# Kernel tuning notes

Hardware: AMD Instinct MI355X
Metric: run time of the kernel (lower is better)

Reference implementation:

```python
"""Hybrid YOCO-style decoder trunk: DEPTH//2 self-decoder layers with dilated sliding-window attention (LongNet mixture of dilations, ALiBi), then DEPTH - DEPTH//2 cross-decoder layers with multi-head latent attention (DeepSeek-V3 MLA) that all read ONE latent K/V computed from the residual stream after the last self-decoder layer. Every layer is a Conformer-style macaron: x += 1/2 SwiGLU(norm x); x += mixer(norm x); x += 1/2 SwiGLU(norm x). All mixing is causal.
Input x: (BATCH, SEQ, D_MODEL) float32. Output: (BATCH, SEQ, D_MODEL).
"""
import jax, jax.numpy as jnp
from jax import lax
import numpy as np

D_MODEL = 2048
BATCH = 1
SEQ = 8192
DEPTH = 4

N_A_LAYERS = DEPTH // 2
N_B_LAYERS = DEPTH - N_A_LAYERS
EPS = 1e-6
D_FF = ((8 * D_MODEL // 3 + 255) // 256) * 256
HEAD_DIM_A = 128
N_HEADS_A = D_MODEL // HEAD_DIM_A
DILATED_BRANCHES = ((128, 1), (512, 4), (2048, 16))
N_HEADS_B = D_MODEL // 128
QK_NOPE_DIM = 128
QK_ROPE_DIM = 64
V_HEAD_DIM = 128
KV_LORA_RANK = D_MODEL // 4
Q_LORA_RANK = D_MODEL // 4
ROPE_THETA = 10000.0
Q_BLOCK = 128


def rms_norm(x, g):
    xf = x.astype(jnp.float32)
    y = xf * lax.rsqrt(jnp.mean(xf * xf, axis=-1, keepdims=True) + EPS)
    return (y * g.astype(jnp.float32)).astype(x.dtype)


def swiglu(h, w_gate, w_up, w_down):
    return (jax.nn.silu(h @ w_gate) * (h @ w_up)) @ w_down


def alibi_slopes(n_heads):
    return jnp.asarray(2.0 ** (-8.0 * (np.arange(n_heads) + 1) / n_heads), dtype=jnp.float32)


def rope_tables(seq):
    inv = 1.0 / (ROPE_THETA ** (jnp.arange(0, QK_ROPE_DIM, 2, dtype=jnp.float32) / QK_ROPE_DIM))
    ang = jnp.arange(seq, dtype=jnp.float32)[:, None] * inv[None, :]
    return jnp.cos(ang), jnp.sin(ang)


def apply_rope(t, cos, sin):
    tf = t.astype(jnp.float32)
    t1, t2 = jnp.split(tf, 2, axis=-1)
    return jnp.concatenate([t1 * cos - t2 * sin, t1 * sin + t2 * cos], axis=-1).astype(t.dtype)


def dilated_branch(q, k, v, window, dilation, slopes):
    """Causal dilated window: query t attends keys t, t-d, ..., t-window.
    q,k,v: (B,S,H,Dh). Returns normalised output (B,S,H,Dh) and log-denominator (B,S,H)."""
    B, S, H, Dh = q.shape
    n = window // dilation
    span = n * dilation
    Sp = -(-S // span) * span
    nb = Sp // span

    def to_blocks(t):
        t = jnp.pad(t, ((0, 0), (0, Sp - S), (0, 0), (0, 0)))
        t = t.reshape(B, Sp // dilation, dilation, H, Dh).transpose(0, 2, 1, 3, 4)
        return t.reshape(B, dilation, nb, n, H, Dh)

    def with_prev(t):
        prev = jnp.pad(t[:, :, :-1], ((0, 0), (0, 0), (1, 0), (0, 0), (0, 0), (0, 0)))
        return jnp.concatenate([prev, t], axis=3)

    qb = to_blocks(q)
    kw = with_prev(to_blocks(k))
    vw = with_prev(to_blocks(v))
    s = jnp.einsum('brcihd,brcjhd->brchij', qb, kw, preferred_element_type=jnp.float32) * (Dh ** -0.5)
    i = jnp.arange(n)[:, None]
    j = jnp.arange(2 * n)[None, :]
    steps = n + i - j
    band = (steps >= 0) & (steps <= n)
    valid = band[None] & ((jnp.arange(nb)[:, None, None] > 0) | (j >= n)[None])
    bias = -slopes[:, None, None] * (dilation * steps).astype(jnp.float32)[None]
    s = jnp.where(valid[None, None, :, None], s + bias[None, None, None], -jnp.inf)
    m = jnp.max(s, axis=-1, keepdims=True)
    p = jnp.exp(s - m)
    l = jnp.sum(p, axis=-1, keepdims=True)
    o = jnp.einsum('brchij,brcjhd->brcihd', (p / l).astype(v.dtype), vw)
    lse = (m + jnp.log(l))[..., 0]
    o = o.reshape(B, dilation, Sp // dilation, H, Dh).transpose(0, 2, 1, 3, 4).reshape(B, Sp, H, Dh)[:, :S]
    lse = lse.transpose(0, 1, 2, 4, 3).reshape(B, dilation, Sp // dilation, H)
    lse = lse.transpose(0, 2, 1, 3).reshape(B, Sp, H)[:, :S]
    return o, lse


def dilated_attention(h, w_qkv, w_o, slopes):
    B, S, _ = h.shape
    qkv = (h @ w_qkv).reshape(B, S, 3, N_HEADS_A, HEAD_DIM_A)
    q, k, v = qkv[:, :, 0], qkv[:, :, 1], qkv[:, :, 2]
    outs, lses = [], []
    for window, dilation in DILATED_BRANCHES:
        o, lse = dilated_branch(q, k, v, window, dilation, slopes)
        outs.append(o)
        lses.append(lse)
    wts = jax.nn.softmax(jnp.stack(lses, axis=0), axis=0)
    o = jnp.einsum('gbsh,gbshd->bshd', wts.astype(q.dtype), jnp.stack(outs, axis=0))
    return o.reshape(B, S, N_HEADS_A * HEAD_DIM_A) @ w_o


def mla_shared_kv(x, kv_norm, b_wdkv, b_ckv_norm, b_wkr, b_wuk, b_wuv, cos, sin):
    h = rms_norm(x, kv_norm)
    c_kv = rms_norm(h @ b_wdkv, b_ckv_norm)
    k_nope = jnp.einsum('bsc,chd->bshd', c_kv, b_wuk)
    v = jnp.einsum('bsc,chd->bshd', c_kv, b_wuv)
    k_rope = apply_rope(h @ b_wkr, cos, sin)
    return k_nope, k_rope, v


def mla_attention(h, k_nope, k_rope, v, w_dq, cq_norm, w_uq, w_o, cos, sin):
    B, S, _ = h.shape
    c_q = rms_norm(h @ w_dq, cq_norm)
    q = jnp.einsum('bsc,chd->bshd', c_q, w_uq)
    q_nope = q[..., :QK_NOPE_DIM]
    q_rope = apply_rope(q[..., QK_NOPE_DIM:], cos[:, None, :], sin[:, None, :])
    nb = S // Q_BLOCK
    qn_b = q_nope.reshape(B, nb, Q_BLOCK, N_HEADS_B, QK_NOPE_DIM).transpose(1, 0, 2, 3, 4)
    qr_b = q_rope.reshape(B, nb, Q_BLOCK, N_HEADS_B, QK_ROPE_DIM).transpose(1, 0, 2, 3, 4)
    starts = jnp.arange(nb, dtype=jnp.int32) * Q_BLOCK
    scale = (QK_NOPE_DIM + QK_ROPE_DIM) ** -0.5
    kpos = jnp.arange(S, dtype=jnp.int32)

    def attend(args):
        qn, qr, start = args
        s = (jnp.einsum('bihd,bjhd->bhij', qn, k_nope, preferred_element_type=jnp.float32)
             + jnp.einsum('bihr,bjr->bhij', qr, k_rope, preferred_element_type=jnp.float32)) * scale
        qpos = start + jnp.arange(Q_BLOCK, dtype=jnp.int32)
        s = jnp.where(kpos[None, :] <= qpos[:, None], s, -jnp.inf)
        p = jax.nn.softmax(s, axis=-1)
        return jnp.einsum('bhij,bjhd->bihd', p.astype(v.dtype), v)

    o = lax.map(attend, (qn_b, qr_b, starts))
    o = o.transpose(1, 0, 2, 3, 4).reshape(B, S, N_HEADS_B * V_HEAD_DIM)
    return o @ w_o


def setup_inputs(seed: int = 0) -> dict:
    key = jax.random.key(seed)
    ks = jax.random.split(key, 24)
    f32 = jnp.float32

    def w(k, shape, fan_in):
        return jax.random.normal(k, shape, f32) * (fan_in ** -0.5)

    def gain(k, shape):
        return 1.0 + 0.01 * jax.random.normal(k, shape, f32)

    D, F = D_MODEL, D_FF
    return {
        "x": jax.random.normal(ks[0], (BATCH, SEQ, D), f32),
        "ffn_norm1": gain(ks[1], (DEPTH, D)),
        "ffn1_wg": w(ks[2], (DEPTH, D, F), D),
        "ffn1_wu": w(ks[3], (DEPTH, D, F), D),
        "ffn1_wd": w(ks[4], (DEPTH, F, D), F),
        "mix_norm": gain(ks[5], (DEPTH, D)),
        "ffn_norm2": gain(ks[6], (DEPTH, D)),
        "ffn2_wg": w(ks[7], (DEPTH, D, F), D),
        "ffn2_wu": w(ks[8], (DEPTH, D, F), D),
        "ffn2_wd": w(ks[9], (DEPTH, F, D), F),
        "a_wqkv": w(ks[10], (N_A_LAYERS, D, 3 * N_HEADS_A * HEAD_DIM_A), D),
        "a_wo": w(ks[11], (N_A_LAYERS, N_HEADS_A * HEAD_DIM_A, D), N_HEADS_A * HEAD_DIM_A),
        "kv_norm": gain(ks[12], (D,)),
        "b_wdkv": w(ks[13], (D, KV_LORA_RANK), D),
        "b_ckv_norm": gain(ks[14], (KV_LORA_RANK,)),
        "b_wkr": w(ks[15], (D, QK_ROPE_DIM), D),
        "b_wuk": w(ks[16], (KV_LORA_RANK, N_HEADS_B, QK_NOPE_DIM), KV_LORA_RANK),
        "b_wuv": w(ks[17], (KV_LORA_RANK, N_HEADS_B, V_HEAD_DIM), KV_LORA_RANK),
        "b_wdq": w(ks[18], (N_B_LAYERS, D, Q_LORA_RANK), D),
        "b_cq_norm": gain(ks[19], (N_B_LAYERS, Q_LORA_RANK)),
        "b_wuq": w(ks[20], (N_B_LAYERS, Q_LORA_RANK, N_HEADS_B, QK_NOPE_DIM + QK_ROPE_DIM), Q_LORA_RANK),
        "b_wo": w(ks[21], (N_B_LAYERS, N_HEADS_B * V_HEAD_DIM, D), N_HEADS_B * V_HEAD_DIM),
        "final_norm": gain(ks[22], (D,)),
    }


def reference(x, ffn_norm1, ffn1_wg, ffn1_wu, ffn1_wd, mix_norm, ffn_norm2, ffn2_wg, ffn2_wu, ffn2_wd,
              a_wqkv, a_wo, kv_norm, b_wdkv, b_ckv_norm, b_wkr, b_wuk, b_wuv,
              b_wdq, b_cq_norm, b_wuq, b_wo, final_norm):
    S = x.shape[1]
    slopes = alibi_slopes(N_HEADS_A)
    cos, sin = rope_tables(S)
    k_nope = k_rope = v_shared = None
    for layer in range(DEPTH):
        if layer == N_A_LAYERS:
            k_nope, k_rope, v_shared = mla_shared_kv(x, kv_norm, b_wdkv, b_ckv_norm, b_wkr, b_wuk, b_wuv, cos, sin)
        x = x + 0.5 * swiglu(rms_norm(x, ffn_norm1[layer]), ffn1_wg[layer], ffn1_wu[layer], ffn1_wd[layer])
        h = rms_norm(x, mix_norm[layer])
        if layer < N_A_LAYERS:
            x = x + dilated_attention(h, a_wqkv[layer], a_wo[layer], slopes)
        else:
            jb = layer - N_A_LAYERS
            x = x + mla_attention(h, k_nope, k_rope, v_shared, b_wdq[jb], b_cq_norm[jb], b_wuq[jb], b_wo[jb], cos, sin)
        x = x + 0.5 * swiglu(rms_norm(x, ffn_norm2[layer]), ffn2_wg[layer], ffn2_wu[layer], ffn2_wd[layer])
    return rms_norm(x, final_norm)
```

## Files before the change

### kernel.hip

```cpp
#include <hip/hip_runtime.h>
#include <cstdio>
#include <cstdint>

#ifndef MK_PER_PHASE
#define MK_PER_PHASE 0
#endif

namespace pg8 {
#define PG8_LAS __attribute__((address_space(3)))
typedef unsigned short bf16_t;
typedef short bf16x8 __attribute__((ext_vector_type(8)));
typedef float f32x4 __attribute__((ext_vector_type(4)));
typedef float f32x2 __attribute__((ext_vector_type(2)));
typedef unsigned u32x4 __attribute__((ext_vector_type(4)));
constexpr int BM = 256, BK = 64, HALF = 128, HTB = HALF * BK * 2  , STAGE_BYTES = 8 * HTB, NXCD = 8, WGM = 8;

__host__ __device__ __forceinline__ int lds_byte(int r, int c) { const int st = (r >> 4) * 2 + (c >> 5), rr = r & 15, cc = c & 31, ob = rr * 64 + cc * 2; return st * 1024 + (ob ^ (((ob >> 9) & 1) << 5)); }
__host__ __device__ __forceinline__ void stage_rc(int b, int& R, int& C) { const int st = b / 1024, sb = b % 1024, swz = sb ^ (((sb >> 9) & 1) << 5); R = (st >> 1) * 16 + swz / 64; C = (st & 1) * 32 + (swz % 64) / 2; }
__host__ __device__ __forceinline__ int perm32(int rho) { const int n = rho >> 4, i = rho & 15; return 8 * (i >> 2) + 4 * n + (i & 3); }

struct Unit { int pm, pn, ks; };
struct Gemm { const bf16_t* A; const bf16_t* Bt; int lda, ldb, K; };

struct StaticOrder {
    int nM, nN, nS, nwg, G, c;
    __host__ __device__ void init(int M, int N, int nS_, int G_, int c_) { nM = M / BM; nN = N / BM; nS = nS_; nwg = nM * nN * nS; G = G_; c = c_; }
    __host__ __device__ bool next(int i, Unit& u) const {
        const long L = (long)i * G + c; if (L >= nwg) return false;
        int wgid = (int)L; { const int q = nwg / NXCD, r = nwg % NXCD, xcd = wgid % NXCD, off = wgid / NXCD; wgid = (xcd < r ? xcd * (q + 1) : r * (q + 1) + (xcd - r) * q) + off; }
        const int nNN = nN * nS, nig = WGM * nNN, gid = wgid / nig, fm = gid * WGM, gsz = (nM - fm) < WGM ? (nM - fm) : WGM;
        u.pm = fm + ((wgid % nig) % gsz); const int pq = (wgid % nig) / gsz; u.pn = pq % nN; u.ks = pq / nN; return true;
    }
    __device__ __forceinline__ void a_ready(const Unit&) const {}
    __device__ __forceinline__ void done(const Unit&) const {}
};

__device__ __forceinline__ unsigned cvt_pk_bf16(float lo, float hi) { unsigned r; asm volatile("v_cvt_pk_bf16_f32 %0, %1, %2" : "=v"(r) : "v"(lo), "v"(hi)); return r; }

__device__ __forceinline__ int opaque_tid() { int t; asm volatile("v_mov_b32 %0, %1" : "=v"(t) : "v"(threadIdx.x)); return t; }
struct EpiBf16 {
    static constexpr bool PERM = true, AFTER_DRAIN = false;
    bf16_t* O; int ldc;
    __device__ __forceinline__ void operator()(const f32x4 (&acc)[2][2][4][2], const Unit& u, int wr, int wc, int fr, int fq) const {
        const int row0 = u.pm * BM + wr * 64 + fr, col0 = u.pn * BM + wc * 32 + 8 * fq;
#pragma unroll
        for (int ai = 0; ai < 2; ++ai)
#pragma unroll
            for (int m = 0; m < 4; ++m) { bf16_t* rowp = O + (size_t)(row0 + ai * HALF + m * 16) * ldc + col0;
#pragma unroll
                for (int bj = 0; bj < 2; ++bj) { const f32x4 v0 = acc[ai][bj][m][0], v1 = acc[ai][bj][m][1];
                    u32x4 w; w.x = cvt_pk_bf16(v0[0], v0[1]); w.y = cvt_pk_bf16(v0[2], v0[3]); w.z = cvt_pk_bf16(v1[0], v1[1]); w.w = cvt_pk_bf16(v1[2], v1[3]);
                    *(u32x4*)(rowp + bj * HALF) = w; } }
    }
};
struct EpiSwiGLU {
    static constexpr bool PERM = true, AFTER_DRAIN = false;
    bf16_t* O; int ldc;
    __device__ __forceinline__ void operator()(const f32x4 (&acc)[2][2][4][2], const Unit& u, int wr, int wc, int fr, int fq) const {
        const int row0 = u.pm * BM + wr * 64 + fr, col0 = u.pn * HALF + wc * 32 + 8 * fq;
#pragma unroll
        for (int ai = 0; ai < 2; ++ai)
#pragma unroll
            for (int m = 0; m < 4; ++m) { bf16_t* rowp = O + (size_t)(row0 + ai * HALF + m * 16) * ldc + col0;
                float r[8];
#pragma unroll
                for (int n = 0; n < 2; ++n)
#pragma unroll
                    for (int e = 0; e < 4; ++e) { const float gv = acc[ai][0][m][n][e], uv = acc[ai][1][m][n][e];
                        const float sg = gv * __builtin_amdgcn_rcpf(1.0f + __builtin_amdgcn_exp2f(-1.4426950408889634f * gv));
                        r[n * 4 + e] = sg * uv; }
                u32x4 w; w.x = cvt_pk_bf16(r[0], r[1]); w.y = cvt_pk_bf16(r[2], r[3]); w.z = cvt_pk_bf16(r[4], r[5]); w.w = cvt_pk_bf16(r[6], r[7]);
                *(u32x4*)rowp = w; }
    }
};
struct EpiResid {
    static constexpr bool PERM = false, AFTER_DRAIN = false;
    const float* base; float* out; int ldc; float scale;
    __device__ __forceinline__ void operator()(const f32x4 (&acc)[2][2][4][2], const Unit& u, int wr, int wc, int fr, int fq) const {
        const int row0 = u.pm * BM + wr * 64 + fr, col0 = u.pn * BM + wc * 32 + 4 * fq;
#pragma unroll
        for (int ai = 0; ai < 2; ++ai)
#pragma unroll
            for (int m = 0; m < 4; ++m) { const size_t off = (size_t)(row0 + ai * HALF + m * 16) * ldc + col0;
                f32x4 b[2][2];
#pragma unroll
                for (int bj = 0; bj < 2; ++bj)
#pragma unroll
                    for (int n = 0; n < 2; ++n) b[bj][n] = *(const f32x4*)(base + off + bj * HALF + n * 16);
#pragma unroll
                for (int bj = 0; bj < 2; ++bj)
#pragma unroll
                    for (int n = 0; n < 2; ++n) *(f32x4*)(out + off + bj * HALF + n * 16) = b[bj][n] + acc[ai][bj][m][n] * scale;
            }
    }
};
struct EpiF32 {
    static constexpr bool PERM = false, AFTER_DRAIN = false;
    float* O; int ldc; size_t slice;
    __device__ __forceinline__ void operator()(const f32x4 (&acc)[2][2][4][2], const Unit& u, int wr, int wc, int fr, int fq) const {
        const int row0 = u.pm * BM + wr * 64 + fr, col0 = u.pn * BM + wc * 32 + 4 * fq; float* Ob = O + (size_t)u.ks * slice;
#pragma unroll
        for (int ai = 0; ai < 2; ++ai)
#pragma unroll
            for (int m = 0; m < 4; ++m) { const size_t off = (size_t)(row0 + ai * HALF + m * 16) * ldc + col0;
#pragma unroll
                for (int bj = 0; bj < 2; ++bj)
#pragma unroll
                    for (int n = 0; n < 2; ++n) *(f32x4*)(Ob + off + bj * HALF + n * 16) = acc[ai][bj][m][n];
            }
    }
};

template <class Epi, class Sched, bool ALIGN_EPI = false, bool SP2 = false>
__device__ __forceinline__ void gemm_phase(PG8_LAS unsigned char* lds, const Gemm g, const Sched& S, const Epi& E) {
    const int tid = opaque_tid(), wid = __builtin_amdgcn_readfirstlane(tid >> 6), lane = tid & 63, wr = wid >> 2, wc = wid & 3, fr = lane & 15, fq = lane >> 4;
    const int K = g.K, nt = K / BK;
#define PG8_UA(u) ((const char*)g.A + ((size_t)(u).pm * BM * g.lda + (size_t)(u).ks * K) * 2)
#define PG8_UB(u) ((const char*)g.Bt + ((size_t)(u).pn * BM * g.ldb + (size_t)(u).ks * K) * 2)
    unsigned voffA[2], voffB[2];
#pragma unroll
    for (int i = 0; i < 2; ++i) { int R, C; stage_rc(tid * 16 + i * 8192, R, C); const int Rb = Epi::PERM ? ((R & ~31) + perm32(R & 31)) : R;
        voffA[i] = (unsigned)(R * g.lda + C) * 2u; voffB[i] = (unsigned)(Rb * g.ldb + C) * 2u; }
    const size_t kstep = (size_t)(BK * 2);
    const size_t hstepA = (size_t)HALF * g.lda * 2, hstepB = (size_t)HALF * g.ldb * 2;
    const unsigned ldsw = (unsigned)wid * 1024u;
    const int aoff = lds_byte(wr * 64 + fr, fq * 8), boff = lds_byte(wc * 32 + fr, fq * 8);
#define PG8_SA(b, h) (((b) * 2 + (h)) * HTB)
#define PG8_SB(b, h) ((4 + (b) * 2 + (h)) * HTB)
#define PG8_STAGE(bufoff, gbase, voff) do { _Pragma("unroll") for (int _i = 0; _i < 2; ++_i) \
        __builtin_amdgcn_global_load_lds((const unsigned*)((const char*)(gbase) + (voff)[_i]), (PG8_LAS unsigned*)(lds + (bufoff) + ldsw + _i * 8192), 16, 0, 0); } while (0)
#define PG8_LDA(dst, b, h) do { _Pragma("unroll") for (int m = 0; m < 4; ++m) _Pragma("unroll") for (int k = 0; k < 2; ++k) dst[m][k] = *(const PG8_LAS bf16x8*)(lds + PG8_SA(b, h) + aoff + m * 2048 + k * 1024); } while (0)
#define PG8_LDB(dst, b, h) do { _Pragma("unroll") for (int n = 0; n < 2; ++n) _Pragma("unroll") for (int k = 0; k < 2; ++k) dst[n][k] = *(const PG8_LAS bf16x8*)(lds + PG8_SB(b, h) + boff + n * 2048 + k * 1024); } while (0)
#define PG8_MMA(ai, bj, At, Bt) do { __builtin_amdgcn_s_setprio(1); _Pragma("unroll") for (int m = 0; m < 4; ++m) _Pragma("unroll") for (int n = 0; n < 2; ++n) _Pragma("unroll") for (int k = 0; k < 2; ++k) \
        acc[ai][bj][m][n] = __builtin_amdgcn_mfma_f32_16x16x32_bf16(Bt[n][k], At[m][k], acc[ai][bj][m][n], 0, 0, 0); __builtin_amdgcn_s_setprio(0); } while (0)
#define PG8_WAIT_V(n) asm volatile("s_waitcnt vmcnt(" #n ")" ::: "memory")
#define PG8_WAIT_L(n) asm volatile("s_waitcnt lgkmcnt(" #n ")" ::: "memory")
#define PG8_BAR __builtin_amdgcn_s_barrier()
#define PG8_SCHED __builtin_amdgcn_sched_barrier(0)
    Unit cur, nxt; int ui = 0;
    if (!S.next(0, cur)) return;
    f32x4 acc[2][2][4][2];
#pragma unroll
    for (int a = 0; a < 2; ++a)
#pragma unroll
        for (int b = 0; b < 2; ++b)
#pragma unroll
            for (int m = 0; m < 4; ++m)
#pragma unroll
                for (int n = 0; n < 2; ++n) acc[a][b][m][n] = (f32x4){0.f, 0.f, 0.f, 0.f};
    bf16x8 At[4][2], B0[2][2], B1[2][2];
    const char* cA = PG8_UA(cur); const char* cB = PG8_UB(cur);
    S.a_ready(cur);
    if constexpr (SP2) {
        PG8_STAGE(PG8_SB(0, 0), cB, voffB); PG8_STAGE(PG8_SB(0, 1), cB + hstepB, voffB); PG8_STAGE(PG8_SA(0, 0), cA, voffA); PG8_STAGE(PG8_SA(0, 1), cA + hstepA, voffA);
        if (wr == 1) PG8_BAR;
        PG8_WAIT_V(2); PG8_BAR;
        PG8_STAGE(PG8_SB(1, 0), cB + kstep, voffB); PG8_STAGE(PG8_SA(1, 0), cA + kstep, voffA); PG8_STAGE(PG8_SB(1, 1), cB + hstepB + kstep, voffB);
        PG8_WAIT_V(6); PG8_BAR;
    } else {
        PG8_STAGE(PG8_SB(0, 0), cB, voffB); PG8_STAGE(PG8_SA(0, 0), cA, voffA); PG8_STAGE(PG8_SB(0, 1), cB + hstepB, voffB); PG8_STAGE(PG8_SA(0, 1), cA + hstepA, voffA);
        if (wr == 1) PG8_BAR;
        PG8_WAIT_V(4); PG8_BAR;
        PG8_STAGE(PG8_SB(1, 0), cB + kstep, voffB); PG8_STAGE(PG8_SA(1, 0), cA + kstep, voffA); PG8_STAGE(PG8_SB(1, 1), cB + hstepB + kstep, voffB);
        PG8_WAIT_V(6); PG8_BAR;
    }
    for (;;) {
        const bool has_next = S.next(ui + 1, nxt);
        const char* nA = has_next ? PG8_UA(nxt) : cA; const char* nB = has_next ? PG8_UB(nxt) : cB;
        for (int t = 0; t < nt; t += 2) {
            const bool last = (t == nt - 2);
            const char* a1 = cA + (size_t)(t + 1) * kstep;
            const char* a2 = last ? nA : cA + (size_t)(t + 2) * kstep; const char* b2 = last ? nB : cB + (size_t)(t + 2) * kstep;
            const char* a3 = a2 + kstep; const char* b3 = b2 + kstep;
            if (last && has_next) S.a_ready(nxt);
            if constexpr (SP2) {
            PG8_LDB(B0, 0, 0); PG8_LDB(B1, 0, 1); PG8_SCHED; PG8_LDA(At, 0, 0); PG8_STAGE(PG8_SA(1, 1), a1 + hstepA, voffA);
            PG8_WAIT_V(8); PG8_WAIT_L(0); PG8_BAR; PG8_MMA(0, 0, At, B0); PG8_MMA(0, 1, At, B1); PG8_BAR; PG8_SCHED;
            PG8_LDA(At, 0, 1); PG8_STAGE(PG8_SB(0, 0), b2, voffB); PG8_STAGE(PG8_SB(0, 1), b2 + hstepB, voffB); PG8_STAGE(PG8_SA(0, 0), a2, voffA);
            PG8_WAIT_V(8); PG8_WAIT_L(0); PG8_BAR; PG8_MMA(1, 0, At, B0); PG8_MMA(1, 1, At, B1); PG8_BAR; PG8_SCHED;
            PG8_LDB(B0, 1, 0); PG8_LDB(B1, 1, 1); PG8_SCHED; PG8_LDA(At, 1, 0); PG8_STAGE(PG8_SA(0, 1), a2 + hstepA, voffA);
            PG8_WAIT_V(8); PG8_WAIT_L(0); PG8_BAR; PG8_MMA(0, 0, At, B0); PG8_MMA(0, 1, At, B1); PG8_BAR; PG8_SCHED;
            PG8_LDA(At, 1, 1); PG8_STAGE(PG8_SB(1, 0), b3, voffB); PG8_STAGE(PG8_SB(1, 1), b3 + hstepB, voffB); PG8_STAGE(PG8_SA(1, 0), a3, voffA);
            PG8_WAIT_V(8); PG8_WAIT_L(0); PG8_BAR; PG8_MMA(1, 0, At, B0); PG8_MMA(1, 1, At, B1); PG8_BAR; PG8_SCHED;
            } else {
            PG8_LDB(B0, 0, 0); PG8_SCHED; PG8_LDA(At, 0, 0); PG8_STAGE(PG8_SA(1, 1), a1 + hstepA, voffA);
            PG8_WAIT_L(8); PG8_BAR; PG8_WAIT_L(0); PG8_MMA(0, 0, At, B0); PG8_BAR; PG8_SCHED;
            PG8_LDB(B1, 0, 1); PG8_STAGE(PG8_SB(0, 0), b2, voffB);
            PG8_BAR; PG8_WAIT_L(0); PG8_MMA(0, 1, At, B1); PG8_BAR;
            PG8_LDA(At, 0, 1); PG8_STAGE(PG8_SA(0, 0), a2, voffA);
            PG8_BAR; PG8_WAIT_L(0); PG8_MMA(1, 0, At, B0); PG8_BAR; PG8_SCHED;
            PG8_STAGE(PG8_SB(0, 1), b2 + hstepB, voffB);
            PG8_WAIT_V(6); PG8_BAR; PG8_MMA(1, 1, At, B1); PG8_BAR;
            PG8_LDB(B0, 1, 0); PG8_SCHED; PG8_LDA(At, 1, 0); PG8_STAGE(PG8_SA(0, 1), a2 + hstepA, voffA);
            PG8_WAIT_L(8); PG8_BAR; PG8_WAIT_L(0); PG8_MMA(0, 0, At, B0); PG8_BAR; PG8_SCHED;
            PG8_LDB(B1, 1, 1); PG8_STAGE(PG8_SB(1, 0), b3, voffB);
            PG8_BAR; PG8_WAIT_L(0); PG8_MMA(0, 1, At, B1); PG8_BAR;
            PG8_LDA(At, 1, 1); PG8_STAGE(PG8_SA(1, 0), a3, voffA);
            PG8_BAR; PG8_WAIT_L(0); PG8_MMA(1, 0, At, B0); PG8_BAR; PG8_SCHED;
            PG8_STAGE(PG8_SB(1, 1), b3 + hstepB, voffB);
            PG8_WAIT_V(6); PG8_BAR; PG8_MMA(1, 1, At, B1); PG8_BAR;
            }
        }
        if constexpr (ALIGN_EPI) { if (wr == 0) PG8_BAR; }
        if constexpr (!Epi::AFTER_DRAIN) { E(acc, cur, wr, wc, fr, fq); S.done(cur); }
        if (!has_next) break;
#pragma unroll
        for (int a = 0; a < 2; ++a)
#pragma unroll
            for (int b = 0; b < 2; ++b)
#pragma unroll
                for (int m = 0; m < 4; ++m)
#pragma unroll
                    for (int n = 0; n < 2; ++n) acc[a][b][m][n] = (f32x4){0.f, 0.f, 0.f, 0.f};
        cur = nxt; cA = nA; cB = nB; ++ui;
        if constexpr (ALIGN_EPI) { if (wr == 1) PG8_BAR; }
    }
    PG8_WAIT_V(0);
    if constexpr (!ALIGN_EPI) { if (wr == 0) PG8_BAR; }
    PG8_BAR;
    if constexpr (Epi::AFTER_DRAIN) { E.fused(acc, cur, wr, wc, fr, fq, lds, wid, lane); S.done(cur); }
#undef PG8_UA
#undef PG8_UB
#undef PG8_SA
#undef PG8_SB
#undef PG8_STAGE
#undef PG8_LDA
#undef PG8_LDB
#undef PG8_MMA
#undef PG8_WAIT_V
#undef PG8_WAIT_L
#undef PG8_BAR
#undef PG8_SCHED
}
}

#define LAS __attribute__((address_space(3)))
#define GAS __attribute__((address_space(1)))
#define XB_TMO      128
#define XB_XCNT(j)  (256  + 64 * (j))
#define XB_XSUB(j)  (1280 + 64 * (j))
#define XB_XGEN(j)  (2304 + 64 * (j))
#define XB_TOP      3328
#define XB_TOPGEN   3392
#define XCD_BAR_WORDS 3456
#define XB_SPIN_CAP (1u << 18)

__device__ __forceinline__ unsigned xb_ld(unsigned* p)              { return __hip_atomic_load(p, __ATOMIC_RELAXED, __HIP_MEMORY_SCOPE_AGENT); }
__device__ __forceinline__ unsigned xb_add(unsigned* p, unsigned v) { return __hip_atomic_fetch_add(p, v, __ATOMIC_RELAXED, __HIP_MEMORY_SCOPE_AGENT); }
__device__ __forceinline__ unsigned xb_xcc_id() { return (unsigned)__builtin_amdgcn_s_getreg((3 << 11) | 20) & 0xFu; }
#define XB_SPIN(cond, bar) do { unsigned _sp = 0; while (cond) { __builtin_amdgcn_s_sleep(1); \
    if ((++_sp & 255u) == 0u) { if (xb_ld(&(bar)[XB_TMO])) break; if (_sp > XB_SPIN_CAP) { atomicAdd(&(bar)[XB_TMO], 1u); break; } } } } while (0)

struct XcdBarrier {
    unsigned* bar; unsigned x;
    volatile LAS unsigned* st;
};

__device__ __forceinline__ XcdBarrier xcd_barrier_post(unsigned* bar, volatile LAS unsigned* st) {
    XcdBarrier b; b.bar = bar; b.x = xb_xcc_id(); b.st = st;
    if (threadIdx.x == 0) (void)xb_add(&bar[XB_XCNT(b.x)], 1u);
    return b;
}
__device__ __forceinline__ void xcd_barrier_complete(unsigned* bar, unsigned x, unsigned& nloc, unsigned& nx) {
    const unsigned G = gridDim.x * gridDim.y * gridDim.z;
    unsigned sum, cnt, mine, sp = 0u;
    for (;;) {
        sum = 0u; cnt = 0u; mine = 0u;
#pragma unroll
        for (unsigned j = 0; j < 16; ++j) { const unsigned c = xb_ld(&bar[XB_XCNT(j)]); sum += c; cnt += (c > 0u) ? 1u : 0u; mine = (j == x) ? c : mine; }
        if (sum == G) break;
        __builtin_amdgcn_s_sleep(1);
        if ((++sp & 255u) == 0u) { if (xb_ld(&bar[XB_TMO])) break; if (sp > XB_SPIN_CAP) { atomicAdd(&bar[XB_TMO], 1u); break; } }
    }
    nloc = mine > 0u ? mine : 1u; nx = cnt > 0u ? cnt : 1u;
}

__device__ __forceinline__ void xcd_barrier(const XcdBarrier& b) {
    asm volatile("s_waitcnt vmcnt(0)" ::: "memory");
    __syncthreads();
    if (threadIdx.x == 0) {
        unsigned* bar = b.bar;
        __builtin_amdgcn_s_waitcnt(0);
        unsigned nloc = b.st[0], nx = b.st[1];
        if (nloc == 0u) { xcd_barrier_complete(bar, b.x, nloc, nx); b.st[0] = nloc; b.st[1] = nx; }
        const unsigned old = xb_add(&bar[XB_XSUB(b.x)], 1u);
        const unsigned gen = old / nloc;
        if (old + 1u == (gen + 1u) * nloc) {
            __builtin_amdgcn_fence(__ATOMIC_RELEASE, "agent");
            asm volatile("s_waitcnt vmcnt(0)" ::: "memory");
            const unsigned og = xb_add(&bar[XB_TOP], 1u);
            const unsigned tg = og / nx;
            if (og + 1u == (tg + 1u) * nx) xb_add(&bar[XB_TOPGEN], 1u);
            else XB_SPIN(xb_ld(&bar[XB_TOPGEN]) == tg, bar);
            __builtin_amdgcn_fence(__ATOMIC_ACQUIRE, "agent");
            xb_add(&bar[XB_XGEN(b.x)], 1u);
            asm volatile("s_waitcnt vmcnt(0)" ::: "memory");
        } else {
            XB_SPIN(xb_ld(&bar[XB_XGEN(b.x)]) == gen, bar);
            __builtin_amdgcn_fence(__ATOMIC_ACQUIRE, "agent");
            asm volatile("s_waitcnt vmcnt(0)" ::: "memory");
        }
    }
    __syncthreads();
}

namespace fa {
typedef short bf16x8 __attribute__((ext_vector_type(8)));
typedef short s16x4 __attribute__((ext_vector_type(4)));
typedef float f32x16 __attribute__((ext_vector_type(16)));
typedef unsigned short bf16;
constexpr int SHM_V = 16384;
constexpr int V_OFF = 0;
constexpr int K_OFF = 2 * SHM_V;
constexpr int SCR_OFF = K_OFF + 2 * 24576;
constexpr float THR = 8.f;

__device__ __forceinline__ int v_rd_base(int lane) { return ((lane & 3) << 3) | (((lane >> 2) & 3) << 6) | (((lane >> 4) & 1) << 5) | (((lane >> 5) & 1) << 8); }
constexpr int v_rd_off(int d0, int ks, int half) { return d0 * 512 + ks * 4096 + half * 2048; }
__device__ __forceinline__ int crow(int r, int hi) { return (r & 3) + 8 * (r >> 2) + 4 * hi; }
__device__ __forceinline__ unsigned cvtpk(float lo, float hi) { unsigned r; asm volatile("v_cvt_pk_bf16_f32 %0, %1, %2" : "=v"(r) : "v"(lo), "v"(hi)); return r; }

template <int DQK>
__device__ __forceinline__ void qkt(f32x16& p0, f32x16& p1, const LAS unsigned char* kbuf, int r32, int hi, const bf16x8* qr) {
    p0 = f32x16{}; p1 = f32x16{};
    if constexpr (DQK == 192) {
        const int x = (r32 >> 1) & 7; const LAS unsigned char* kb[4];
#pragma unroll
        for (int e = 0; e < 4; ++e) kb[e] = kbuf + r32 * 384 + (((2 * e + hi) ^ x) << 4);
#pragma unroll
        for (int d0 = 0; d0 < 12; ++d0) { const LAS unsigned char* a = kb[d0 & 3] + (d0 >> 2) * 128;
            const bf16x8 b0 = *(const LAS bf16x8*)a, b1 = *(const LAS bf16x8*)(a + 32 * 384);
            p0 = __builtin_amdgcn_mfma_f32_32x32x16_bf16(b0, qr[d0], p0, 0, 0, 0);
            p1 = __builtin_amdgcn_mfma_f32_32x32x16_bf16(b1, qr[d0], p1, 0, 0, 0); }
    } else {
        const int x = r32 & 7; const LAS unsigned char* kb[4];
#pragma unroll
        for (int e = 0; e < 4; ++e) kb[e] = kbuf + r32 * 256 + (((2 * e + hi) ^ x) << 4);
#pragma unroll
        for (int d0 = 0; d0 < 8; ++d0) { const LAS unsigned char* a = kb[d0 & 3] + (d0 >> 2) * 128;
            const bf16x8 b0 = *(const LAS bf16x8*)a, b1 = *(const LAS bf16x8*)(a + 32 * 256);
            p0 = __builtin_amdgcn_mfma_f32_32x32x16_bf16(b0, qr[d0], p0, 0, 0, 0);
            p1 = __builtin_amdgcn_mfma_f32_32x32x16_bf16(b1, qr[d0], p1, 0, 0, 0); }
    }
}
__device__ __forceinline__ void pv_tile(f32x16* o, unsigned vb0, bf16x8 pa0, bf16x8 pa1, bf16x8 pa2, bf16x8 pa3) {
#define TRRD(dst, off) asm volatile("ds_read_b64_tr_b16 %0, %1 offset:%2" : "=&v"(dst) : "v"(vb0), "i"(off) : "memory")
#define PV_D0(d0) do { s16x4 l0, l1, l2, l3, h0, h1, h2, h3; constexpr int b_ = v_rd_off(d0, 0, 0); \
        TRRD(l0, b_); TRRD(h0, b_ + 2048); TRRD(l1, b_ + 4096); TRRD(h1, b_ + 6144); TRRD(l2, b_ + 8192); TRRD(h2, b_ + 10240); TRRD(l3, b_ + 12288); TRRD(h3, b_ + 14336); \
        asm volatile("s_waitcnt lgkmcnt(0)" ::: "memory"); __builtin_amdgcn_sched_barrier(0); \
        o[d0] = __builtin_amdgcn_mfma_f32_32x32x16_bf16(pa0, (bf16x8){l0[0], l0[1], l0[2], l0[3], h0[0], h0[1], h0[2], h0[3]}, o[d0], 0, 0, 0);   \
        o[d0] = __builtin_amdgcn_mfma_f32_32x32x16_bf16(pa1, (bf16x8){l1[0], l1[1], l1[2], l1[3], h1[0], h1[1], h1[2], h1[3]}, o[d0], 0, 0, 0);   \
        o[d0] = __builtin_amdgcn_mfma_f32_32x32x16_bf16(pa2, (bf16x8){l2[0], l2[1], l2[2], l2[3], h2[0], h2[1], h2[2], h2[3]}, o[d0], 0, 0, 0);   \
        o[d0] = __builtin_amdgcn_mfma_f32_32x32x16_bf16(pa3, (bf16x8){l3[0], l3[1], l3[2], l3[3], h3[0], h3[1], h3[2], h3[3]}, o[d0], 0, 0, 0); } while (0)
    PV_D0(0); PV_D0(1); PV_D0(2); PV_D0(3);
#undef PV_D0
#undef TRRD
}

struct UnitArgs {
    const bf16* Q; size_t qs;
    const bf16* K; size_t ks;
    const bf16* Kr; size_t krs;
    const bf16* V; size_t vs;
    bf16* O; size_t os;
    float* lse; size_t ls;
    int q0;
    int W;
    float scale;
    float bias;
};

template <int DQK, bool ALIBI>
__device__ __forceinline__ void attn_unit(LAS unsigned char* lds, const UnitArgs& u) {
    constexpr int KROW = DQK * 2, SHM_K = 64 * KROW, NKP = SHM_K / 8192, CPR = DQK / 8;
    const int tid = pg8::opaque_tid(), wid = __builtin_amdgcn_readfirstlane(tid >> 6), lane = tid & 63, r32 = lane & 31, hi = lane >> 5;
    const int W = u.W, q0 = u.q0;
    const int lowk = q0 - W + 1, j_lo = lowk > 0 ? lowk / 64 : 0, j_hi = (q0 + 255) / 64 + 1, NT = j_hi - j_lo;
    const int qlo = q0 + wid * 32;
    const float C2 = 1.4426950408889634f * u.scale;
    bf16x8 qr[DQK / 16];
    { const bf16* qp = u.Q + (size_t)(qlo + r32) * u.qs + hi * 8;
#pragma unroll
      for (int d0 = 0; d0 < DQK / 16; ++d0) qr[d0] = *(const bf16x8*)(qp + d0 * 16); }
    const char* ksrc[NKP]; size_t kstep[NKP]; const char* vsrc[2];
#pragma unroll
    for (int i = 0; i < NKP; ++i) { const int L = (wid * NKP + i) * 64 + lane, row = L / CPR, cs = L % CPR;
        const int chunk = (DQK == 192) ? (cs ^ ((row >> 1) & 7)) : (cs ^ (row & 7));
        if (DQK == 192 && chunk >= 16) { ksrc[i] = (const char*)(u.Kr + (size_t)(j_lo * 64 + row) * u.krs + (chunk - 16) * 8); kstep[i] = 64 * u.krs * 2; }
        else { ksrc[i] = (const char*)(u.K + (size_t)(j_lo * 64 + row) * u.ks + chunk * 8); kstep[i] = 64 * u.ks * 2; } }
#pragma unroll
    for (int i = 0; i < 2; ++i) { const int L = (wid * 2 + i) * 64 + lane, sub = L >> 5, rem = L & 31, kk = (sub >> 2) * 8 + (rem >> 2);
        const int k = (kk & ~0xC) | ((kk & 4) << 1) | ((kk & 8) >> 1), c = (sub & 3) * 32 + (rem & 3) * 8;
        vsrc[i] = (const char*)(u.V + (size_t)(j_lo * 64 + k) * u.vs + c); }
    const size_t vstep = 64 * u.vs * 2;
#define FA_ISSUE(buf) do { \
        _Pragma("unroll") for (int i_ = 0; i_ < NKP; ++i_) { __builtin_amdgcn_global_load_lds((const unsigned*)ksrc[i_], (LAS unsigned*)(lds + K_OFF + (buf) * SHM_K + (wid * NKP + i_) * 1024), 16, 0, 0); ksrc[i_] += kstep[i_]; } \
        _Pragma("unroll") for (int i_ = 0; i_ < 2; ++i_) { __builtin_amdgcn_global_load_lds((const unsigned*)vsrc[i_], (LAS unsigned*)(lds + V_OFF + (buf) * SHM_V + (wid * 2 + i_) * 1024), 16, 0, 0); vsrc[i_] += vstep; } } while (0)
    LAS float* scr = (LAS float*)(lds + SCR_OFF) + wid * 64; LAS float* li_l = scr; LAS float* al_l = scr + 32;
    const unsigned vbase = (unsigned)(size_t)(lds + V_OFF) + (unsigned)v_rd_base(lane);
    float m_reg = -1e30f, l_reg = 0.f; f32x16 o[4] = {};
    FA_ISSUE(0);
    for (int t = 0; t < NT; ++t) {
        asm volatile("s_waitcnt vmcnt(0)" ::: "memory"); __builtin_amdgcn_s_barrier(); asm volatile("" ::: "memory");
        const int b = t & 1;
        if (t + 1 < NT) FA_ISSUE(b ^ 1);
        const int kb = (j_lo + t) * 64;
        const bool act = (kb <= qlo + 31) && (kb + 63 >= qlo - W + 1);
        if (act) {
            f32x16 p0, p1;
            qkt<DQK>(p0, p1, lds + K_OFF + b * SHM_K, r32, hi, qr);
            const int dq = qlo + r32 - kb - 4 * hi;
            if (ALIBI) { const float dqf = (float)dq, nb = -u.bias;
#pragma unroll
                for (int r = 0; r < 16; ++r) { const float c = (float)((r & 3) + 8 * (r >> 2));
                    p0[r] = fmaf(nb, dqf - c, p0[r]); p1[r] = fmaf(nb, dqf - c - 32.f, p1[r]); } }
            if (kb + 63 > qlo || kb <= qlo + 31 - W) { const float NEG = -__builtin_inff();
#pragma unroll
                for (int r = 0; r < 16; ++r) { const int c = (r & 3) + 8 * (r >> 2);
                    if ((unsigned)(dq - c) >= (unsigned)W) p0[r] = NEG;
                    if ((unsigned)(dq - c - 32) >= (unsigned)W) p1[r] = NEG; } }
            float pmax = p0[0];
#pragma unroll
            for (int r = 1; r < 16; ++r) pmax = fmaxf(pmax, p0[r]);
#pragma unroll
            for (int r = 0; r < 16; ++r) pmax = fmaxf(pmax, p1[r]);
            { auto rr = __builtin_amdgcn_permlane32_swap(__float_as_uint(pmax), __float_as_uint(pmax), false, false);
              pmax = fmaxf(__uint_as_float(rr[0]), __uint_as_float(rr[1])); }
            float mn, alpha;
            if (__builtin_expect(__all((pmax - m_reg) * u.scale <= THR), 1)) { mn = m_reg; alpha = 1.f; }
            else { mn = fmaxf(m_reg, pmax); alpha = __builtin_amdgcn_exp2f((m_reg - mn) * C2); m_reg = mn; }
            const float mnL = -mn * C2;
#pragma unroll
            for (int r = 0; r < 16; ++r) { p0[r] = __builtin_amdgcn_exp2f(fmaf(p0[r], C2, mnL)); p1[r] = __builtin_amdgcn_exp2f(fmaf(p1[r], C2, mnL)); }
            float ps = 0.f;
#pragma unroll
            for (int r = 0; r < 16; ++r) ps += p0[r];
#pragma unroll
            for (int r = 0; r < 16; ++r) ps += p1[r];
            { auto rr = __builtin_amdgcn_permlane32_swap(__float_as_uint(ps), __float_as_uint(ps), false, false);
              ps = __uint_as_float(rr[0]) + __uint_as_float(rr[1]); }
            l_reg = l_reg * alpha + ps;
            bf16x8 pa0, pa1, pa2, pa3;
#define PK4(P, B_, OUT) do { unsigned a0 = cvtpk(P[B_+0], P[B_+1]), a1 = cvtpk(P[B_+2], P[B_+3]);                          \
        unsigned b0 = cvtpk(P[B_+4], P[B_+5]), b1 = cvtpk(P[B_+6], P[B_+7]);                                             \
        auto r0 = __builtin_amdgcn_permlane32_swap(a0, b0, false, false); auto r1 = __builtin_amdgcn_permlane32_swap(a1, b1, false, false); \
        pg8::u32x4 w = {r0[0], r1[0], r0[1], r1[1]}; OUT = __builtin_bit_cast(bf16x8, w); } while (0)
            PK4(p0, 0, pa0); PK4(p0, 8, pa1); PK4(p1, 0, pa2); PK4(p1, 8, pa3);
#undef PK4
            if (__any(alpha < 1.f)) { if (hi == 0) al_l[r32] = alpha; asm volatile("s_waitcnt lgkmcnt(0)" ::: "memory");
#pragma unroll
                for (int r = 0; r < 16; ++r) { const float a = al_l[crow(r, hi)];
#pragma unroll
                    for (int d_ = 0; d_ < 4; ++d_) o[d_][r] *= a; }
                asm volatile("s_waitcnt lgkmcnt(0)" ::: "memory"); }
            pv_tile(o, vbase + b * SHM_V, pa0, pa1, pa2, pa3);
        }
    }
#undef FA_ISSUE
    if (hi == 0) li_l[r32] = l_reg; asm volatile("s_waitcnt lgkmcnt(0)" ::: "memory");
    bf16* Ow = u.O + (size_t)qlo * u.os;
#pragma unroll
    for (int r = 0; r < 16; ++r) { const int orow = crow(r, hi); const float rl = __builtin_amdgcn_rcpf(li_l[orow]);
#pragma unroll
        for (int d0 = 0; d0 < 4; ++d0) { const float v = o[d0][r] * rl; const float vn = __shfl_xor(v, 1);
            if ((r32 & 1) == 0) *(unsigned*)(Ow + (size_t)orow * u.os + d0 * 32 + r32) = cvtpk(v, vn); } }
    if (u.lse != nullptr && hi == 0) u.lse[(size_t)(qlo + r32) * u.ls] = m_reg * u.scale + __logf(l_reg);
    asm volatile("s_waitcnt lgkmcnt(0)" ::: "memory"); __builtin_amdgcn_s_barrier(); asm volatile("" ::: "memory");
}
}

constexpr int SEQ = 8192, DM = 2048, FF = 5632, NHEAD = 16, HD = 128;
constexpr int NQKV = 3 * DM, NUP = 2 * FF;
constexpr int KVR = 512, NKV1 = 768  , NUKV = 4096, QLR = 512, NQ = NHEAD * 192;
constexpr float EPS = 1e-6f;

constexpr size_t MiB = 1u << 20;
constexpr size_t WS_CTL = 0, CTL_ZERO_BYTES = 1 * MiB;
constexpr size_t WS_ROPE = 1 * MiB;
constexpr size_t WS_W = 4 * MiB;
constexpr size_t WGU_B = (size_t)NUP * DM * 2, WD_B = (size_t)DM * FF * 2, WFFN_B = WGU_B + WD_B;
constexpr size_t WS_WA = WS_W + 8 * WFFN_B, WA_B = 32 * MiB;
constexpr size_t WS_WKV = WS_WA + 2 * WA_B;
constexpr size_t WS_WB = WS_WKV + 8 * MiB, WB_B = 16 * MiB;
constexpr size_t WS_HB = WS_WB + 2 * WB_B;
constexpr size_t WS_ACT = WS_HB + 32 * MiB;
constexpr size_t WS_QKV = WS_ACT + 88 * MiB;
constexpr size_t WS_AO = WS_QKV + 96 * MiB;
constexpr size_t WS_KV = WS_AO + 32 * MiB;
constexpr size_t WS_KR = WS_KV + 64 * MiB;
constexpr size_t WS_CB = WS_KR + 1 * MiB;
constexpr size_t WS_OG = WS_CB + 8 * MiB;
constexpr size_t WS_LSE = WS_OG + 96 * MiB;
constexpr size_t WS_END = WS_LSE + 2 * MiB;
static_assert(WGU_B == 44 * MiB && WD_B == 22 * MiB, "weight sizes");
constexpr int CW_TMO = 0, CW_BAR = 4096;

constexpr int RING_OFF = 0, RING_BYTES = 131072;
constexpr int LDSCTL_OFF = RING_BYTES, MISC_OFF = LDSCTL_OFF + 320;
constexpr int LDS_BYTES = 147456;
constexpr int NWAVES = 8;

typedef unsigned short bf16;
typedef unsigned v4u __attribute__((ext_vector_type(4)));
typedef unsigned v2u __attribute__((ext_vector_type(2)));
typedef float f32x4 __attribute__((ext_vector_type(4)));
typedef float f32x2 __attribute__((ext_vector_type(2)));
#define LDS_WAIT() asm volatile("s_waitcnt lgkmcnt(0)" ::: "memory")
#define VM_WAIT() asm volatile("s_waitcnt vmcnt(0)" ::: "memory")
__device__ __forceinline__ unsigned f2bf(float f) { unsigned u = __builtin_bit_cast(unsigned, f); return (u + 0x7fffu + ((u >> 16) & 1u)) >> 16; }
__device__ __forceinline__ unsigned pk2(float lo, float hi) { return f2bf(lo) | (f2bf(hi) << 16); }
__device__ __forceinline__ float bflo(unsigned u) { return __builtin_bit_cast(float, u << 16); }
__device__ __forceinline__ float bfhi(unsigned u) { return __builtin_bit_cast(float, u & 0xffff0000u); }
__device__ __forceinline__ float wave_sum(float v) {
#pragma unroll
    for (int o = 1; o < 64; o <<= 1) v += __shfl_xor(v, o);
    return v;
}

struct Frame { LAS unsigned char* lds; unsigned* ctl; int tid, lane, wave, G, gw, NGW; };

__device__ __forceinline__ void tr_item(const float* W, int ldw, bf16* WT, int K, int drow0, int k0, int n0, LAS float* scr, int lane) {
#pragma unroll 8
    for (int i = 0; i < 32; ++i) { const int kk = 2 * i + (lane >> 5); scr[kk * 33 + (lane & 31)] = W[(size_t)(k0 + kk) * ldw + n0 + (lane & 31)]; }
    LDS_WAIT(); asm volatile("" ::: "memory");
    const int c = lane & 7;
#pragma unroll
    for (int j = 0; j < 4; ++j) { const int n = (lane >> 3) + 8 * j; const LAS float* s = scr + (8 * c) * 33 + n;
        v4u o; o.x = pk2(s[0 * 33], s[1 * 33]); o.y = pk2(s[2 * 33], s[3 * 33]); o.z = pk2(s[4 * 33], s[5 * 33]); o.w = pk2(s[6 * 33], s[7 * 33]);
        *(v4u*)(WT + (size_t)(drow0 + n) * K + k0 + 8 * c) = o; }
    LDS_WAIT(); asm volatile("" ::: "memory");
}
__device__ __forceinline__ void tr_mat(const float* W, int K, int N, bf16* WT, int rowoff, int mode, int r, LAS float* scr, int lane) {
    const int nbk = N / 32, kb = r / nbk, nb = r % nbk, n0 = nb * 32;
    const int drow0 = rowoff + (mode ? ((n0 >> 7) * 256 + (n0 & 127)) : n0);
    tr_item(W, N, WT, K, drow0, kb * 64, n0, scr, lane);
}

struct Args { const float* in[23]; float* out; unsigned char* ws; int ph_lo, ph_hi; };

__device__ __forceinline__ void p0_prologue(const Frame& F, const Args& a) {
    LAS float* scr = (LAS float*)(F.lds + RING_OFF + F.wave * 16384);
    unsigned char* ws = a.ws;
    constexpr int I_FFN1 = (DM / 64) * (FF / 32);
    constexpr int I_FFN = 3 * I_FFN1;
    constexpr int I_QKV = (DM / 64) * (NQKV / 32), I_O = (DM / 64) * (DM / 32), I_A = I_QKV + I_O;
    constexpr int I_DKV = (DM / 64) * (KVR / 32), I_KR = (DM / 64) * (64 / 32), I_UK = (KVR / 64) * (DM / 32), I_KV = I_DKV + I_KR + 2 * I_UK;
    constexpr int I_DQ = (DM / 64) * (QLR / 32), I_UQ = (QLR / 64) * (NQ / 32), I_B = I_DQ + I_UQ + I_O;
    constexpr int NITEMS = 8 * I_FFN + 2 * I_A + I_KV + 2 * I_B;
    for (int it = F.gw; it < NITEMS; it += F.NGW) {
        int r = it;
        if (r < 8 * I_FFN) { const int s = r / I_FFN; r -= s * I_FFN; const int layer = s >> 1, which = s & 1;
            bf16* wgu = (bf16*)(ws + WS_W + (size_t)s * WFFN_B); bf16* wd = (bf16*)(ws + WS_W + (size_t)s * WFFN_B + WGU_B);
            if (r < I_FFN1) { tr_mat(a.in[which ? 7 : 2] + (size_t)layer * DM * FF, DM, FF, wgu, 0, 1, r, scr, F.lane); continue; } r -= I_FFN1;
            if (r < I_FFN1) { tr_mat(a.in[which ? 8 : 3] + (size_t)layer * DM * FF, DM, FF, wgu, 128, 1, r, scr, F.lane); continue; } r -= I_FFN1;
            tr_mat(a.in[which ? 9 : 4] + (size_t)layer * FF * DM, FF, DM, wd, 0, 0, r, scr, F.lane); continue; }
        r -= 8 * I_FFN;
        if (r < 2 * I_A) { const int l = r / I_A; r -= l * I_A;
            bf16* wqkv = (bf16*)(ws + WS_WA + (size_t)l * WA_B); bf16* wo = (bf16*)(ws + WS_WA + (size_t)l * WA_B + 24 * MiB);
            if (r < I_QKV) { tr_mat(a.in[10] + (size_t)l * DM * NQKV, DM, NQKV, wqkv, 0, 0, r, scr, F.lane); continue; } r -= I_QKV;
            tr_mat(a.in[11] + (size_t)l * DM * DM, DM, DM, wo, 0, 0, r, scr, F.lane); continue; }
        r -= 2 * I_A;
        if (r < I_KV) { bf16* wdkv = (bf16*)(ws + WS_WKV); bf16* wukv = (bf16*)(ws + WS_WKV + 3 * MiB);
            if (r < I_DKV) { tr_mat(a.in[13], DM, KVR, wdkv, 0, 0, r, scr, F.lane); continue; } r -= I_DKV;
            if (r < I_KR) { tr_mat(a.in[15], DM, 64, wdkv, KVR, 0, r, scr, F.lane); continue; } r -= I_KR;
            if (r < I_UK) { tr_mat(a.in[16], KVR, DM, wukv, 0, 0, r, scr, F.lane); continue; } r -= I_UK;
            tr_mat(a.in[17], KVR, DM, wukv, DM, 0, r, scr, F.lane); continue; }
        r -= I_KV;
        { const int l = r / I_B; r -= l * I_B;
            bf16* wdq = (bf16*)(ws + WS_WB + (size_t)l * WB_B); bf16* wuq = (bf16*)(ws + WS_WB + (size_t)l * WB_B + 2 * MiB); bf16* wo = (bf16*)(ws + WS_WB + (size_t)l * WB_B + 8 * MiB);
            if (r < I_DQ) { tr_mat(a.in[18] + (size_t)l * DM * QLR, DM, QLR, wdq, 0, 0, r, scr, F.lane); continue; } r -= I_DQ;
            if (r < I_UQ) { tr_mat(a.in[20] + (size_t)l * QLR * NQ, QLR, NQ, wuq, 0, 0, r, scr, F.lane); continue; } r -= I_UQ;
            tr_mat(a.in[21] + (size_t)l * DM * DM, DM, DM, wo, 0, 0, r, scr, F.lane); }
    }
    const int gt = blockIdx.x * (NWAVES * 64) + F.tid, NGT = F.G * NWAVES * 64;
    { v4u* z = (v4u*)(ws + WS_WKV + (size_t)576 * DM * 2); const v4u zero = {0u, 0u, 0u, 0u};
      for (int i = gt; i < (NKV1 - 576) * DM * 2 / 16; i += NGT) z[i] = zero; }
    { f32x2* tab = (f32x2*)(ws + WS_ROPE);
      for (int i = gt; i < SEQ * 32; i += NGT) { const int pos = i >> 5, j = i & 31;
          const float inv = 1.0f / exp2f((float)j * (13.287712379549449f / 32.0f));
          const float ang = (float)pos * inv;
          double t = (double)ang * 0.15915494309189535; t -= floor(t); const float tf = (float)t;
          f32x2 cs; cs.x = __builtin_amdgcn_cosf(tf); cs.y = __builtin_amdgcn_sinf(tf); tab[i] = cs; } }
}

__device__ __forceinline__ void norm_rows_bf16(const Frame& F, const float* x, const float* gain, bf16* out) {
    for (int m = F.gw; m < SEQ; m += F.NGW) {
        const f32x4* xr = (const f32x4*)(x + (size_t)m * DM) + F.lane; const f32x4* g4 = (const f32x4*)gain + F.lane;
        f32x4 v[8]; float s = 0.f;
#pragma unroll
        for (int j = 0; j < 8; ++j) { v[j] = xr[64 * j]; s += (v[j].x * v[j].x + v[j].y * v[j].y) + (v[j].z * v[j].z + v[j].w * v[j].w); }
        const float rstd = 1.0f / sqrtf(wave_sum(s) * (1.0f / DM) + EPS);
        v2u* o = (v2u*)(out + (size_t)m * DM) + F.lane;
#pragma unroll
        for (int j = 0; j < 8; ++j) { const f32x4 g = g4[64 * j]; v2u w; w.x = pk2(v[j].x * rstd * g.x, v[j].y * rstd * g.y); w.y = pk2(v[j].z * rstd * g.z, v[j].w * rstd * g.w); o[64 * j] = w; }
    }
}
__device__ __forceinline__ void norm_rows_f32(const Frame& F, const float* x, const float* gain, float* out) {
    for (int m = F.gw; m < SEQ; m += F.NGW) {
        const f32x4* xr = (const f32x4*)(x + (size_t)m * DM) + F.lane; const f32x4* g4 = (const f32x4*)gain + F.lane;
        f32x4 v[8]; float s = 0.f;
#pragma unroll
        for (int j = 0; j < 8; ++j) { v[j] = xr[64 * j]; s += (v[j].x * v[j].x + v[j].y * v[j].y) + (v[j].z * v[j].z + v[j].w * v[j].w); }
        const float rstd = 1.0f / sqrtf(wave_sum(s) * (1.0f / DM) + EPS);
        f32x4* o = (f32x4*)(out + (size_t)m * DM) + F.lane;
#pragma unroll
        for (int j = 0; j < 8; ++j) { const f32x4 g = g4[64 * j]; o[64 * j] = v[j] * rstd * g; }
    }
}
template <int NS, int LD, bool KR>
__device__ __forceinline__ void latent_post(const Frame& F, const float* raw, const float* gain, bf16* cb, bf16* kr, const f32x2* ropetab) {
    for (int m = F.gw; m < SEQ; m += F.NGW) {
        f32x4 v0 = {0.f, 0.f, 0.f, 0.f}, v1 = {0.f, 0.f, 0.f, 0.f}; float t1 = 0.f, t2 = 0.f;
#pragma unroll
        for (int p = 0; p < NS; ++p) { const float* rr = raw + (size_t)p * SEQ * LD + (size_t)m * LD;
            v0 += *(const f32x4*)(rr + 8 * F.lane); v1 += *(const f32x4*)(rr + 8 * F.lane + 4);
            if (KR) { t1 += rr[512 + (F.lane & 31)]; t2 += rr[544 + (F.lane & 31)]; } }
        const float s = (v0.x * v0.x + v0.y * v0.y) + (v0.z * v0.z + v0.w * v0.w) + (v1.x * v1.x + v1.y * v1.y) + (v1.z * v1.z + v1.w * v1.w);
        const float rstd = 1.0f / sqrtf(wave_sum(s) * (1.0f / 512.0f) + EPS);
        const f32x4 g0 = *(const f32x4*)(gain + 8 * F.lane), g1 = *(const f32x4*)(gain + 8 * F.lane + 4);
        v4u w; w.x = pk2(v0.x * rstd * g0.x, v0.y * rstd * g0.y); w.y = pk2(v0.z * rstd * g0.z, v0.w * rstd * g0.w);
        w.z = pk2(v1.x * rstd * g1.x, v1.y * rstd * g1.y); w.w = pk2(v1.z * rstd * g1.z, v1.w * rstd * g1.w);
        *(v4u*)(cb + (size_t)m * 512 + 8 * F.lane) = w;
        if (KR) { const f32x2 cs = ropetab[m * 32 + (F.lane & 31)];
            const float r = (F.lane < 32) ? (t1 * cs.x - t2 * cs.y) : (t1 * cs.y + t2 * cs.x);
            kr[(size_t)m * 64 + F.lane] = (bf16)f2bf(r); }
    }
}
__device__ __forceinline__ void q_rope(const Frame& F, bf16* q, const f32x2* ropetab) {
    for (int m = F.gw; m < SEQ; m += F.NGW) {
        bf16* qr = q + (size_t)m * NQ;
#pragma unroll
        for (int k = 0; k < 8; ++k) { const int pi = k * 64 + F.lane, h = pi >> 5, j = pi & 31;
            const f32x2 cs = ropetab[m * 32 + j];
            const float t1 = bflo(qr[h * 192 + 128 + j]), t2 = bflo(qr[h * 192 + 160 + j]);
            qr[h * 192 + 128 + j] = (bf16)f2bf(t1 * cs.x - t2 * cs.y); qr[h * 192 + 160 + j] = (bf16)f2bf(t1 * cs.y + t2 * cs.x); }
    }
}

__device__ __forceinline__ void attn_dilated_phase(LAS unsigned char* lds, const bf16* qkv, bf16* og, float* lse, int G, int bx) {
    for (int uix = bx; uix < 3 * 512; uix += G) {
        const int g = uix >> 9, rem = uix & 511, h = rem & 15, rb = rem >> 4, d = 1 << (2 * g), r = rb & (d - 1), b = rb >> (2 * g);
        const float slope = exp2f(-0.5f * (float)(h + 1)), scale = 0.08838834764831845f;
        fa::UnitArgs u;
        u.Q = qkv + (size_t)r * NQKV + h * HD; u.qs = (size_t)d * NQKV; u.K = u.Q + DM; u.ks = u.qs; u.Kr = nullptr; u.krs = 0; u.V = u.Q + 2 * DM; u.vs = u.qs;
        u.O = og + (size_t)g * SEQ * DM + (size_t)r * DM + h * HD; u.os = (size_t)d * DM; u.lse = lse + (size_t)g * SEQ * NHEAD + r * NHEAD + h; u.ls = (size_t)d * NHEAD;
        u.q0 = b * 256; u.W = 129; u.scale = scale; u.bias = slope * (float)d / scale;
        fa::attn_unit<128, true>(lds, u);
    }
}
__device__ __forceinline__ void attn_combine_phase(const Frame& F, const bf16* og, const float* lse, bf16* ao) {
    for (int p = F.gw; p < SEQ; p += F.NGW) {
#pragma unroll
        for (int j = 0; j < 4; ++j) { const int c0 = (j * 64 + F.lane) * 8, h = c0 >> 7;
            const float l0 = lse[(size_t)p * NHEAD + h], l1 = lse[(size_t)(SEQ + p) * NHEAD + h], l2 = lse[(size_t)(2 * SEQ + p) * NHEAD + h];
            const float mx = fmaxf(l0, fmaxf(l1, l2)); float w0 = __expf(l0 - mx), w1 = __expf(l1 - mx), w2 = __expf(l2 - mx);
            const float inv = 1.0f / (w0 + w1 + w2); w0 *= inv; w1 *= inv; w2 *= inv;
            const v4u a = *(const v4u*)(og + (size_t)p * DM + c0), b = *(const v4u*)(og + (size_t)(SEQ + p) * DM + c0), c = *(const v4u*)(og + (size_t)(2 * SEQ + p) * DM + c0);
            v4u o;
#pragma unroll
            for (int e = 0; e < 4; ++e) o[e] = pk2(w0 * bflo(a[e]) + w1 * bflo(b[e]) + w2 * bflo(c[e]), w0 * bfhi(a[e]) + w1 * bfhi(b[e]) + w2 * bfhi(c[e]));
            *(v4u*)(ao + (size_t)p * DM + c0) = o; }
    }
}
__device__ __forceinline__ void attn_mla_phase(LAS unsigned char* lds, const bf16* q, const bf16* kv, const bf16* kr, bf16* ao, int G, int bx) {
    for (int it = bx; it < 256; it += G) {
        const int xcd = it & 7, idx = it >> 3, h = xcd * 2 + (idx >> 4), pr = idx & 15;
        for (int pass = 0; pass < 2; ++pass) {
            fa::UnitArgs u;
            u.Q = q + h * 192; u.qs = NQ; u.K = kv + h * HD; u.ks = NUKV; u.Kr = kr; u.krs = 64; u.V = kv + DM + h * HD; u.vs = NUKV;
            u.O = ao + h * HD; u.os = DM; u.lse = nullptr; u.ls = 0; u.q0 = (pass ? 31 - pr : pr) * 256; u.W = 1 << 30; u.scale = 0.07216878364870322f; u.bias = 0.f;
            fa::attn_unit<192, false>(lds, u);
        }
    }
}

__global__ void __launch_bounds__(NWAVES * 64, 2) mk_fwd(Args args) {
    extern __shared__ __attribute__((aligned(16))) unsigned char lds_raw[];
    LAS unsigned char* const LDSB = (LAS unsigned char*)lds_raw;
    volatile LAS unsigned* MISC = (volatile LAS unsigned*)(LDSB + MISC_OFF);
    unsigned char* ws = args.ws;
    unsigned* const CTL = (unsigned*)(ws + WS_CTL);
    for (int u = threadIdx.x; u < (LDS_BYTES - LDSCTL_OFF) / 4; u += NWAVES * 64) ((LAS unsigned*)(LDSB + LDSCTL_OFF))[u] = 0u;
    __syncthreads();
    XcdBarrier bar; bar.bar = CTL + CW_BAR; bar.x = 0; bar.st = nullptr;
    if (!MK_PER_PHASE) bar = xcd_barrier_post(CTL + CW_BAR, MISC + 8);
    const int lo = args.ph_lo, hi = args.ph_hi;
    int ph = 0;
#define PH_BEGIN if (ph >= lo && ph < hi) { Frame F; F.lds = LDSB; F.ctl = CTL; F.tid = pg8::opaque_tid(); F.lane = F.tid & 63; F.wave = __builtin_amdgcn_readfirstlane(F.tid >> 6); F.G = gridDim.x; F.gw = blockIdx.x * NWAVES + F.wave; F.NGW = F.G * NWAVES;
#define PH_END } ++ph; if (!MK_PER_PHASE && ph > lo && ph < hi) xcd_barrier(bar);

    float* X = args.out;
    bf16* HB = (bf16*)(ws + WS_HB); bf16* ACT = (bf16*)(ws + WS_ACT); bf16* QKV = (bf16*)(ws + WS_QKV); bf16* AO = (bf16*)(ws + WS_AO);
    bf16* KV = (bf16*)(ws + WS_KV); bf16* KR = (bf16*)(ws + WS_KR); bf16* CB = (bf16*)(ws + WS_CB);
    float* RAW = (float*)(ws + WS_ACT); bf16* OG = (bf16*)(ws + WS_OG); float* LSE = (float*)(ws + WS_LSE);
    const f32x2* ROPETAB = (const f32x2*)(ws + WS_ROPE);
    const int bx = blockIdx.x;

    PH_BEGIN p0_prologue(F, args); PH_END

    for (int s = 0; s < 8; ++s) {
        const int layer = s >> 1, which = s & 1;
        const float* xin = (s == 0) ? args.in[0] : X;
        if (s == 4) {
            PH_BEGIN norm_rows_bf16(F, X, args.in[12], HB); PH_END
            PH_BEGIN { pg8::Gemm g{HB, (const bf16*)(ws + WS_WKV), DM, DM, DM / 2}; pg8::StaticOrder S; S.init(SEQ, NKV1, 2, F.G, bx);
                       pg8::EpiF32 E{RAW, NKV1, (size_t)SEQ * NKV1};
                       pg8::gemm_phase<pg8::EpiF32, pg8::StaticOrder, true, true>(F.lds + RING_OFF, g, S, E); } PH_END
            PH_BEGIN latent_post<2, NKV1, true>(F, RAW, args.in[14], CB, KR, ROPETAB); PH_END
            PH_BEGIN { pg8::Gemm g{CB, (const bf16*)(ws + WS_WKV + 3 * MiB), KVR, KVR, KVR}; pg8::StaticOrder S; S.init(SEQ, NUKV, 1, F.G, bx);
                       pg8::EpiBf16 E{KV, NUKV};
                       pg8::gemm_phase<pg8::EpiBf16, pg8::StaticOrder, true, true>(F.lds + RING_OFF, g, S, E); } PH_END
        }
        PH_BEGIN norm_rows_bf16(F, xin, args.in[which ? 6 : 1] + (size_t)layer * DM, HB); PH_END
        PH_BEGIN { pg8::Gemm g{HB, (const bf16*)(ws + WS_W + (size_t)s * WFFN_B), DM, DM, DM}; pg8::StaticOrder S; S.init(SEQ, NUP, 1, F.G, bx);
                   pg8::EpiSwiGLU E{ACT, FF};
                   pg8::gemm_phase<pg8::EpiSwiGLU, pg8::StaticOrder, true, true>(F.lds + RING_OFF, g, S, E); } PH_END
        PH_BEGIN { pg8::Gemm g{ACT, (const bf16*)(ws + WS_W + (size_t)s * WFFN_B + WGU_B), FF, FF, FF}; pg8::StaticOrder S; S.init(SEQ, DM, 1, F.G, bx);
                   pg8::EpiResid E{xin, X, DM, 0.5f};
                   pg8::gemm_phase<pg8::EpiResid, pg8::StaticOrder, true, true>(F.lds + RING_OFF, g, S, E); } PH_END
        if (which == 0) {
            PH_BEGIN norm_rows_bf16(F, X, args.in[5] + (size_t)layer * DM, HB); PH_END
            if (layer < 2) {
                PH_BEGIN { pg8::Gemm g{HB, (const bf16*)(ws + WS_WA + (size_t)layer * WA_B), DM, DM, DM}; pg8::StaticOrder S; S.init(SEQ, NQKV, 1, F.G, bx);
                           pg8::EpiBf16 E{QKV, NQKV};
                           pg8::gemm_phase<pg8::EpiBf16, pg8::StaticOrder, true, true>(F.lds + RING_OFF, g, S, E); } PH_END
                PH_BEGIN attn_dilated_phase(F.lds + RING_OFF, QKV, OG, LSE, F.G, bx); PH_END
                PH_BEGIN attn_combine_phase(F, OG, LSE, AO); PH_END
                PH_BEGIN { pg8::Gemm g{AO, (const bf16*)(ws + WS_WA + (size_t)layer * WA_B + 24 * MiB), DM, DM, DM}; pg8::StaticOrder S; S.init(SEQ, DM, 1, F.G, bx);
                           pg8::EpiResid E{X, X, DM, 1.0f};
                           pg8::gemm_phase<pg8::EpiResid, pg8::StaticOrder, true, true>(F.lds + RING_OFF, g, S, E); } PH_END
            } else {
                const int jb = layer - 2;
                PH_BEGIN { pg8::Gemm g{HB, (const bf16*)(ws + WS_WB + (size_t)jb * WB_B), DM, DM, DM / 4}; pg8::StaticOrder S; S.init(SEQ, QLR, 4, F.G, bx);
                           pg8::EpiF32 E{RAW, QLR, (size_t)SEQ * QLR};
                           pg8::gemm_phase<pg8::EpiF32, pg8::StaticOrder, true, true>(F.lds + RING_OFF, g, S, E); } PH_END
                PH_BEGIN latent_post<4, QLR, false>(F, RAW, args.in[19] + (size_t)jb * QLR, CB, nullptr, ROPETAB); PH_END
                PH_BEGIN { pg8::Gemm g{CB, (const bf16*)(ws + WS_WB + (size_t)jb * WB_B + 2 * MiB), QLR, QLR, QLR}; pg8::StaticOrder S; S.init(SEQ, NQ, 1, F.G, bx);
                           pg8::EpiBf16 E{QKV, NQ};
                           pg8::gemm_phase<pg8::EpiBf16, pg8::StaticOrder, true, true>(F.lds + RING_OFF, g, S, E); } PH_END
                PH_BEGIN q_rope(F, QKV, ROPETAB); PH_END
                PH_BEGIN attn_mla_phase(F.lds + RING_OFF, QKV, KV, KR, AO, F.G, bx); PH_END
                PH_BEGIN { pg8::Gemm g{AO, (const bf16*)(ws + WS_WB + (size_t)jb * WB_B + 8 * MiB), DM, DM, DM}; pg8::StaticOrder S; S.init(SEQ, DM, 1, F.G, bx);
                           pg8::EpiResid E{X, X, DM, 1.0f};
                           pg8::gemm_phase<pg8::EpiResid, pg8::StaticOrder, true, true>(F.lds + RING_OFF, g, S, E); } PH_END
            }
        }
    }
    PH_BEGIN norm_rows_f32(F, X, args.in[22], X); PH_END
#undef PH_BEGIN
#undef PH_END
}
constexpr int N_PHASES = 1 + 8 * 3 + 2 * 5 + 2 * 7 + 4 + 1;

extern "C" void kernel_launch(void* const* d_in, const int* in_sizes, int n_in, void* d_out, int out_size, void* d_ws, size_t ws_size, hipStream_t stream) {
    static int grid = 0;
    if (grid == 0) {
        if (n_in != 23 || in_sizes[0] != SEQ * DM || out_size != SEQ * DM || ws_size < WS_END) {
            fprintf(stderr, "kernel_launch: shape/workspace mismatch: n_in %d in0 %d out %d ws %zu (need %zu); nothing launched\n", n_in, n_in > 0 ? in_sizes[0] : -1, out_size, ws_size, (size_t)WS_END); grid = -1; return; }
        int dev = 0, cus = 0, per_cu = 0;
        if (hipGetDevice(&dev) != hipSuccess || hipDeviceGetAttribute(&cus, hipDeviceAttributeMultiprocessorCount, dev) != hipSuccess) { fprintf(stderr, "kernel_launch: device query failed\n"); grid = -1; return; }
        if (hipFuncSetAttribute((const void*)mk_fwd, hipFuncAttributeMaxDynamicSharedMemorySize, LDS_BYTES) != hipSuccess) { fprintf(stderr, "kernel_launch: hipFuncSetAttribute failed\n"); grid = -1; return; }
        if (hipOccupancyMaxActiveBlocksPerMultiprocessor(&per_cu, (const void*)mk_fwd, NWAVES * 64, LDS_BYTES) != hipSuccess || per_cu < 1)
            fprintf(stderr, "kernel_launch: note: occupancy query reports %d workgroups per CU\n", per_cu);
        (void)hipGetLastError();
        grid = cus;
    }
    if (grid < 0) return;
    if (hipMemsetAsync((char*)d_ws + WS_CTL, 0, CTL_ZERO_BYTES, stream) != hipSuccess) { fprintf(stderr, "kernel_launch: memset failed\n"); return; }
    Args a{};
    for (int i = 0; i < 23; ++i) a.in[i] = (const float*)d_in[i];
    a.out = (float*)d_out; a.ws = (unsigned char*)d_ws;
#if MK_PER_PHASE
    for (int p = 0; p < N_PHASES; ++p) { a.ph_lo = p; a.ph_hi = p + 1; hipLaunchKernelGGL(mk_fwd, dim3(grid), dim3(NWAVES * 64), LDS_BYTES, stream, a); }
#else
    a.ph_lo = 0; a.ph_hi = N_PHASES;
    hipLaunchKernelGGL(mk_fwd, dim3(grid), dim3(NWAVES * 64), LDS_BYTES, stream, a);
#endif
    const hipError_t le = hipPeekAtLastError();
    if (le != hipSuccess) fprintf(stderr, "kernel_launch: launch failed: %s\n", hipGetErrorName(le));
}
```

Baseline: 6.666 ms.

## Fuse RMSNorm into GEMM epilogues via per-row sum-of-squares and folded gains

Removes the standalone RMSNorm phases. Norm gains are folded into the transposed bf16 weights at prep time. The residual GEMM epilogue now also writes a bf16 copy of x and per-tile partial sums of squares. Consuming GEMMs build a per-row rstd table in LDS and scale accumulators in the epilogue. This saves phases and grid barriers plus a full read and write of the activations per norm, at the cost of requiring exactly one 256x256 unit per workgroup (256 CUs) and normalising after bf16 rounding of the un-normalised x.

```diff
diff --git a/kernel.hip b/kernel.hip
--- a/kernel.hip
+++ b/kernel.hip
@@ -25,7 +25,7 @@
 struct StaticOrder {
     int nM, nN, nS, nwg, G, c;
     __host__ __device__ void init(int M, int N, int nS_, int G_, int c_) { nM = M / BM; nN = N / BM; nS = nS_; nwg = nM * nN * nS; G = G_; c = c_; }
-    __host__ __device__ bool next(int i, Unit& u) const {
+    __host__ __device__ __forceinline__ bool next(int i, Unit& u) const {
         const long L = (long)i * G + c; if (L >= nwg) return false;
         int wgid = (int)L; { const int q = nwg / NXCD, r = nwg % NXCD, xcd = wgid % NXCD, off = wgid / NXCD; wgid = (xcd < r ? xcd * (q + 1) : r * (q + 1) + (xcd - r) * q) + off; }
         const int nNN = nN * nS, nig = WGM * nNN, gid = wgid / nig, fm = gid * WGM, gsz = (nM - fm) < WGM ? (nM - fm) : WGM;
@@ -40,43 +40,47 @@
 __device__ __forceinline__ int opaque_tid() { int t; asm volatile("v_mov_b32 %0, %1" : "=v"(t) : "v"(threadIdx.x)); return t; }
 struct EpiBf16 {
     static constexpr bool PERM = true, AFTER_DRAIN = false;
-    bf16_t* O; int ldc;
+    bf16_t* O; int ldc; const PG8_LAS float* tab; int fm256;
     __device__ __forceinline__ void operator()(const f32x4 (&acc)[2][2][4][2], const Unit& u, int wr, int wc, int fr, int fq) const {
         const int row0 = u.pm * BM + wr * 64 + fr, col0 = u.pn * BM + wc * 32 + 8 * fq;
 #pragma unroll
         for (int ai = 0; ai < 2; ++ai)
 #pragma unroll
-            for (int m = 0; m < 4; ++m) { bf16_t* rowp = O + (size_t)(row0 + ai * HALF + m * 16) * ldc + col0;
-#pragma unroll
-                for (int bj = 0; bj < 2; ++bj) { const f32x4 v0 = acc[ai][bj][m][0], v1 = acc[ai][bj][m][1];
+            for (int m = 0; m < 4; ++m) { const int row = row0 + ai * HALF + m * 16; bf16_t* rowp = O + (size_t)row * ldc + col0;
+                const float rs = tab ? tab[row - fm256] : 1.0f;
+#pragma unroll
+                for (int bj = 0; bj < 2; ++bj) { const f32x4 v0 = acc[ai][bj][m][0] * rs, v1 = acc[ai][bj][m][1] * rs;
                     u32x4 w; w.x = cvt_pk_bf16(v0[0], v0[1]); w.y = cvt_pk_bf16(v0[2], v0[3]); w.z = cvt_pk_bf16(v1[0], v1[1]); w.w = cvt_pk_bf16(v1[2], v1[3]);
                     *(u32x4*)(rowp + bj * HALF) = w; } }
     }
 };
 struct EpiSwiGLU {
     static constexpr bool PERM = true, AFTER_DRAIN = false;
-    bf16_t* O; int ldc;
+    bf16_t* O; int ldc; const PG8_LAS float* tab; int fm256;
     __device__ __forceinline__ void operator()(const f32x4 (&acc)[2][2][4][2], const Unit& u, int wr, int wc, int fr, int fq) const {
         const int row0 = u.pm * BM + wr * 64 + fr, col0 = u.pn * HALF + wc * 32 + 8 * fq;
 #pragma unroll
         for (int ai = 0; ai < 2; ++ai)
 #pragma unroll
-            for (int m = 0; m < 4; ++m) { bf16_t* rowp = O + (size_t)(row0 + ai * HALF + m * 16) * ldc + col0;
+            for (int m = 0; m < 4; ++m) { const int row = row0 + ai * HALF + m * 16; bf16_t* rowp = O + (size_t)row * ldc + col0;
+                const float rs = tab[row - fm256];
                 float r[8];
 #pragma unroll
                 for (int n = 0; n < 2; ++n)
 #pragma unroll
-                    for (int e = 0; e < 4; ++e) { const float gv = acc[ai][0][m][n][e], uv = acc[ai][1][m][n][e];
+                    for (int e = 0; e < 4; ++e) { const float gv = acc[ai][0][m][n][e] * rs, uv = acc[ai][1][m][n][e] * rs;
                         const float sg = gv * __builtin_amdgcn_rcpf(1.0f + __builtin_amdgcn_exp2f(-1.4426950408889634f * gv));
                         r[n * 4 + e] = sg * uv; }
                 u32x4 w; w.x = cvt_pk_bf16(r[0], r[1]); w.y = cvt_pk_bf16(r[2], r[3]); w.z = cvt_pk_bf16(r[4], r[5]); w.w = cvt_pk_bf16(r[6], r[7]);
                 *(u32x4*)rowp = w; }
     }
 };
-struct EpiResid {
-    static constexpr bool PERM = false, AFTER_DRAIN = false;
-    const float* base; float* out; int ldc; float scale;
-    __device__ __forceinline__ void operator()(const f32x4 (&acc)[2][2][4][2], const Unit& u, int wr, int wc, int fr, int fq) const {
+struct EpiResidStats {
+    static constexpr bool PERM = false, AFTER_DRAIN = true;
+    const float* base; float* out; bf16_t* xb; float* ssq; int ldc; float scale;
+    __device__ __forceinline__ void fused(const f32x4 (&acc)[2][2][4][2], const Unit& u, int wr, int wc, int fr, int fq, PG8_LAS unsigned char* lds, int wid, int lane) const {
+        typedef unsigned u32x2 __attribute__((ext_vector_type(2)));
+        PG8_LAS float* P = (PG8_LAS float*)lds;
         const int row0 = u.pm * BM + wr * 64 + fr, col0 = u.pn * BM + wc * 32 + 4 * fq;
 #pragma unroll
         for (int ai = 0; ai < 2; ++ai)
@@ -87,11 +91,21 @@
                 for (int bj = 0; bj < 2; ++bj)
 #pragma unroll
                     for (int n = 0; n < 2; ++n) b[bj][n] = *(const f32x4*)(base + off + bj * HALF + n * 16);
+                float s = 0.f;
 #pragma unroll
                 for (int bj = 0; bj < 2; ++bj)
 #pragma unroll
-                    for (int n = 0; n < 2; ++n) *(f32x4*)(out + off + bj * HALF + n * 16) = b[bj][n] + acc[ai][bj][m][n] * scale;
+                    for (int n = 0; n < 2; ++n) { const f32x4 v = b[bj][n] + acc[ai][bj][m][n] * scale;
+                        *(f32x4*)(out + off + bj * HALF + n * 16) = v;
+                        u32x2 w; w.x = cvt_pk_bf16(v[0], v[1]); w.y = cvt_pk_bf16(v[2], v[3]); *(u32x2*)(xb + off + bj * HALF + n * 16) = w;
+                        s += (v[0] * v[0] + v[1] * v[1]) + (v[2] * v[2] + v[3] * v[3]); }
+                s += __shfl_xor(s, 16); s += __shfl_xor(s, 32);
+                if (fq == 0) P[(ai * HALF + wr * 64 + m * 16 + fr) * 4 + wc] = s;
             }
+        asm volatile("s_waitcnt lgkmcnt(0)" ::: "memory"); __builtin_amdgcn_s_barrier(); asm volatile("" ::: "memory");
+        const int t = wid * 64 + lane;
+        if (t < 256) { const f32x4 p = *(const PG8_LAS f32x4*)(P + t * 4); ssq[(size_t)(u.pm * BM + t) * 8 + u.pn] = (p[0] + p[1]) + (p[2] + p[3]); }
+        asm volatile("s_waitcnt lgkmcnt(0)" ::: "memory"); __builtin_amdgcn_s_barrier(); asm volatile("" ::: "memory");
     }
 };
 struct EpiF32 {
@@ -491,12 +505,14 @@
 constexpr size_t WS_CB = WS_KR + 1 * MiB;
 constexpr size_t WS_OG = WS_CB + 8 * MiB;
 constexpr size_t WS_LSE = WS_OG + 96 * MiB;
-constexpr size_t WS_END = WS_LSE + 2 * MiB;
+constexpr size_t WS_SSQ = WS_LSE + 2 * MiB;
+constexpr size_t WS_END = WS_SSQ + 1 * MiB;
 static_assert(WGU_B == 44 * MiB && WD_B == 22 * MiB, "weight sizes");
 constexpr int CW_TMO = 0, CW_BAR = 4096;
 
 constexpr int RING_OFF = 0, RING_BYTES = 131072;
 constexpr int LDSCTL_OFF = RING_BYTES, MISC_OFF = LDSCTL_OFF + 320;
+constexpr int TAB_OFF = RING_BYTES + 1024;
 constexpr int LDS_BYTES = 147456;
 constexpr int NWAVES = 8;
 
@@ -519,21 +535,23 @@
 
 struct Frame { LAS unsigned char* lds; unsigned* ctl; int tid, lane, wave, G, gw, NGW; };
 
-__device__ __forceinline__ void tr_item(const float* W, int ldw, bf16* WT, int K, int drow0, int k0, int n0, LAS float* scr, int lane) {
+__device__ __forceinline__ void tr_item(const float* W, int ldw, bf16* WT, int K, int drow0, int k0, int n0, LAS float* scr, int lane, const float* gain) {
 #pragma unroll 8
     for (int i = 0; i < 32; ++i) { const int kk = 2 * i + (lane >> 5); scr[kk * 33 + (lane & 31)] = W[(size_t)(k0 + kk) * ldw + n0 + (lane & 31)]; }
     LDS_WAIT(); asm volatile("" ::: "memory");
     const int c = lane & 7;
+    f32x4 g0 = {1.f, 1.f, 1.f, 1.f}, g1 = {1.f, 1.f, 1.f, 1.f};
+    if (gain) { g0 = *(const f32x4*)(gain + k0 + 8 * c); g1 = *(const f32x4*)(gain + k0 + 8 * c + 4); }
 #pragma unroll
     for (int j = 0; j < 4; ++j) { const int n = (lane >> 3) + 8 * j; const LAS float* s = scr + (8 * c) * 33 + n;
-        v4u o; o.x = pk2(s[0 * 33], s[1 * 33]); o.y = pk2(s[2 * 33], s[3 * 33]); o.z = pk2(s[4 * 33], s[5 * 33]); o.w = pk2(s[6 * 33], s[7 * 33]);
+        v4u o; o.x = pk2(s[0 * 33] * g0.x, s[1 * 33] * g0.y); o.y = pk2(s[2 * 33] * g0.z, s[3 * 33] * g0.w); o.z = pk2(s[4 * 33] * g1.x, s[5 * 33] * g1.y); o.w = pk2(s[6 * 33] * g1.z, s[7 * 33] * g1.w);
         *(v4u*)(WT + (size_t)(drow0 + n) * K + k0 + 8 * c) = o; }
     LDS_WAIT(); asm volatile("" ::: "memory");
 }
-__device__ __forceinline__ void tr_mat(const float* W, int K, int N, bf16* WT, int rowoff, int mode, int r, LAS float* scr, int lane) {
+__device__ __forceinline__ void tr_mat(const float* W, int K, int N, bf16* WT, int rowoff, int mode, int r, LAS float* scr, int lane, const float* gain) {
     const int nbk = N / 32, kb = r / nbk, nb = r % nbk, n0 = nb * 32;
     const int drow0 = rowoff + (mode ? ((n0 >> 7) * 256 + (n0 & 127)) : n0);
-    tr_item(W, N, WT, K, drow0, kb * 64, n0, scr, lane);
+    tr_item(W, N, WT, K, drow0, kb * 64, n0, scr, lane, gain);
 }
 
 struct Args { const float* in[23]; float* out; unsigned char* ws; int ph_lo, ph_hi; };
@@ -551,26 +569,26 @@
         int r = it;
         if (r < 8 * I_FFN) { const int s = r / I_FFN; r -= s * I_FFN; const int layer = s >> 1, which = s & 1;
             bf16* wgu = (bf16*)(ws + WS_W + (size_t)s * WFFN_B); bf16* wd = (bf16*)(ws + WS_W + (size_t)s * WFFN_B + WGU_B);
-            if (r < I_FFN1) { tr_mat(a.in[which ? 7 : 2] + (size_t)layer * DM * FF, DM, FF, wgu, 0, 1, r, scr, F.lane); continue; } r -= I_FFN1;
-            if (r < I_FFN1) { tr_mat(a.in[which ? 8 : 3] + (size_t)layer * DM * FF, DM, FF, wgu, 128, 1, r, scr, F.lane); continue; } r -= I_FFN1;
-            tr_mat(a.in[which ? 9 : 4] + (size_t)layer * FF * DM, FF, DM, wd, 0, 0, r, scr, F.lane); continue; }
+            if (r < I_FFN1) { tr_mat(a.in[which ? 7 : 2] + (size_t)layer * DM * FF, DM, FF, wgu, 0, 1, r, scr, F.lane, a.in[which ? 6 : 1] + (size_t)layer * DM); continue; } r -= I_FFN1;
+            if (r < I_FFN1) { tr_mat(a.in[which ? 8 : 3] + (size_t)layer * DM * FF, DM, FF, wgu, 128, 1, r, scr, F.lane, a.in[which ? 6 : 1] + (size_t)layer * DM); continue; } r -= I_FFN1;
+            tr_mat(a.in[which ? 9 : 4] + (size_t)layer * FF * DM, FF, DM, wd, 0, 0, r, scr, F.lane, nullptr); continue; }
         r -= 8 * I_FFN;
         if (r < 2 * I_A) { const int l = r / I_A; r -= l * I_A;
             bf16* wqkv = (bf16*)(ws + WS_WA + (size_t)l * WA_B); bf16* wo = (bf16*)(ws + WS_WA + (size_t)l * WA_B + 24 * MiB);
-            if (r < I_QKV) { tr_mat(a.in[10] + (size_t)l * DM * NQKV, DM, NQKV, wqkv, 0, 0, r, scr, F.lane); continue; } r -= I_QKV;
-            tr_mat(a.in[11] + (size_t)l * DM * DM, DM, DM, wo, 0, 0, r, scr, F.lane); continue; }
+            if (r < I_QKV) { tr_mat(a.in[10] + (size_t)l * DM * NQKV, DM, NQKV, wqkv, 0, 0, r, scr, F.lane, a.in[5] + (size_t)l * DM); continue; } r -= I_QKV;
+            tr_mat(a.in[11] + (size_t)l * DM * DM, DM, DM, wo, 0, 0, r, scr, F.lane, nullptr); continue; }
         r -= 2 * I_A;
         if (r < I_KV) { bf16* wdkv = (bf16*)(ws + WS_WKV); bf16* wukv = (bf16*)(ws + WS_WKV + 3 * MiB);
-            if (r < I_DKV) { tr_mat(a.in[13], DM, KVR, wdkv, 0, 0, r, scr, F.lane); continue; } r -= I_DKV;
-            if (r < I_KR) { tr_mat(a.in[15], DM, 64, wdkv, KVR, 0, r, scr, F.lane); continue; } r -= I_KR;
-            if (r < I_UK) { tr_mat(a.in[16], KVR, DM, wukv, 0, 0, r, scr, F.lane); continue; } r -= I_UK;
-            tr_mat(a.in[17], KVR, DM, wukv, DM, 0, r, scr, F.lane); continue; }
+            if (r < I_DKV) { tr_mat(a.in[13], DM, KVR, wdkv, 0, 0, r, scr, F.lane, a.in[12]); continue; } r -= I_DKV;
+            if (r < I_KR) { tr_mat(a.in[15], DM, 64, wdkv, KVR, 0, r, scr, F.lane, a.in[12]); continue; } r -= I_KR;
+            if (r < I_UK) { tr_mat(a.in[16], KVR, DM, wukv, 0, 0, r, scr, F.lane, nullptr); continue; } r -= I_UK;
+            tr_mat(a.in[17], KVR, DM, wukv, DM, 0, r, scr, F.lane, nullptr); continue; }
         r -= I_KV;
         { const int l = r / I_B; r -= l * I_B;
             bf16* wdq = (bf16*)(ws + WS_WB + (size_t)l * WB_B); bf16* wuq = (bf16*)(ws + WS_WB + (size_t)l * WB_B + 2 * MiB); bf16* wo = (bf16*)(ws + WS_WB + (size_t)l * WB_B + 8 * MiB);
-            if (r < I_DQ) { tr_mat(a.in[18] + (size_t)l * DM * QLR, DM, QLR, wdq, 0, 0, r, scr, F.lane); continue; } r -= I_DQ;
-            if (r < I_UQ) { tr_mat(a.in[20] + (size_t)l * QLR * NQ, QLR, NQ, wuq, 0, 0, r, scr, F.lane); continue; } r -= I_UQ;
-            tr_mat(a.in[21] + (size_t)l * DM * DM, DM, DM, wo, 0, 0, r, scr, F.lane); }
+            if (r < I_DQ) { tr_mat(a.in[18] + (size_t)l * DM * QLR, DM, QLR, wdq, 0, 0, r, scr, F.lane, a.in[5] + (size_t)(2 + l) * DM); continue; } r -= I_DQ;
+            if (r < I_UQ) { tr_mat(a.in[20] + (size_t)l * QLR * NQ, QLR, NQ, wuq, 0, 0, r, scr, F.lane, nullptr); continue; } r -= I_UQ;
+            tr_mat(a.in[21] + (size_t)l * DM * DM, DM, DM, wo, 0, 0, r, scr, F.lane, nullptr); }
     }
     const int gt = blockIdx.x * (NWAVES * 64) + F.tid, NGT = F.G * NWAVES * 64;
     { v4u* z = (v4u*)(ws + WS_WKV + (size_t)576 * DM * 2); const v4u zero = {0u, 0u, 0u, 0u};
@@ -581,6 +599,19 @@
           const float ang = (float)pos * inv;
           double t = (double)ang * 0.15915494309189535; t -= floor(t); const float tf = (float)t;
           f32x2 cs; cs.x = __builtin_amdgcn_cosf(tf); cs.y = __builtin_amdgcn_sinf(tf); tab[i] = cs; } }
+    { bf16* xb = (bf16*)(ws + WS_HB); float* ssq = (float*)(ws + WS_SSQ); const float* x = a.in[0];
+      for (int m = F.gw; m < SEQ; m += F.NGW) {
+          const f32x4* xr = (const f32x4*)(x + (size_t)m * DM) + F.lane; v2u* o = (v2u*)(xb + (size_t)m * DM) + F.lane; float s = 0.f;
+#pragma unroll
+          for (int j = 0; j < 8; ++j) { const f32x4 v = xr[64 * j]; s += (v.x * v.x + v.y * v.y) + (v.z * v.z + v.w * v.w); v2u w; w.x = pk2(v.x, v.y); w.y = pk2(v.z, v.w); o[64 * j] = w; }
+          s = wave_sum(s);
+          if (F.lane < 8) ssq[(size_t)m * 8 + F.lane] = (F.lane == 0) ? s : 0.f; } }
+}
+__device__ __forceinline__ void fill_rstd_tab(const Frame& F, const float* ssq, int fm256) {
+    LAS float* tab = (LAS float*)(F.lds + TAB_OFF);
+    for (int i = F.tid; i < 2048; i += NWAVES * 64) { const f32x4 a = *(const f32x4*)(ssq + (size_t)(fm256 + i) * 8), b = *(const f32x4*)(ssq + (size_t)(fm256 + i) * 8 + 4);
+        const float s = ((a.x + a.y) + (a.z + a.w)) + ((b.x + b.y) + (b.z + b.w)); tab[i] = 1.0f / sqrtf(s * (1.0f / DM) + EPS); }
+    __syncthreads();
 }
 
 __device__ __forceinline__ void norm_rows_bf16(const Frame& F, const float* x, const float* gain, bf16* out) {
@@ -608,13 +639,16 @@
     }
 }
 template <int NS, int LD, bool KR>
-__device__ __forceinline__ void latent_post(const Frame& F, const float* raw, const float* gain, bf16* cb, bf16* kr, const f32x2* ropetab) {
+__device__ __forceinline__ void latent_post(const Frame& F, const float* raw, const float* gain, bf16* cb, bf16* kr, const f32x2* ropetab, const float* ssq) {
     for (int m = F.gw; m < SEQ; m += F.NGW) {
         f32x4 v0 = {0.f, 0.f, 0.f, 0.f}, v1 = {0.f, 0.f, 0.f, 0.f}; float t1 = 0.f, t2 = 0.f;
+        const f32x4 qa = *(const f32x4*)(ssq + (size_t)m * 8), qb = *(const f32x4*)(ssq + (size_t)m * 8 + 4);
+        const float rsx = 1.0f / sqrtf((((qa.x + qa.y) + (qa.z + qa.w)) + ((qb.x + qb.y) + (qb.z + qb.w))) * (1.0f / DM) + EPS);
 #pragma unroll
         for (int p = 0; p < NS; ++p) { const float* rr = raw + (size_t)p * SEQ * LD + (size_t)m * LD;
             v0 += *(const f32x4*)(rr + 8 * F.lane); v1 += *(const f32x4*)(rr + 8 * F.lane + 4);
             if (KR) { t1 += rr[512 + (F.lane & 31)]; t2 += rr[544 + (F.lane & 31)]; } }
+        v0 *= rsx; v1 *= rsx; t1 *= rsx; t2 *= rsx;
         const float s = (v0.x * v0.x + v0.y * v0.y) + (v0.z * v0.z + v0.w * v0.w) + (v1.x * v1.x + v1.y * v1.y) + (v1.z * v1.z + v1.w * v1.w);
         const float rstd = 1.0f / sqrtf(wave_sum(s) * (1.0f / 512.0f) + EPS);
         const f32x4 g0 = *(const f32x4*)(gain + 8 * F.lane), g1 = *(const f32x4*)(gain + 8 * F.lane + 4);
@@ -674,7 +708,10 @@
     }
 }
 
+typedef const volatile Args __attribute__((address_space(4))) KArgs;
 __global__ void __launch_bounds__(NWAVES * 64, 2) mk_fwd(Args args) {
+    KArgs* const ka = (KArgs*)__builtin_amdgcn_kernarg_segment_ptr();
+#define IN(k) ((const float*)ka->in[k])
     extern __shared__ __attribute__((aligned(16))) unsigned char lds_raw[];
     LAS unsigned char* const LDSB = (LAS unsigned char*)lds_raw;
     volatile LAS unsigned* MISC = (volatile LAS unsigned*)(LDSB + MISC_OFF);
@@ -690,7 +727,7 @@
 #define PH_END } ++ph; if (!MK_PER_PHASE && ph > lo && ph < hi) xcd_barrier(bar);
 
     float* X = args.out;
-    bf16* HB = (bf16*)(ws + WS_HB); bf16* ACT = (bf16*)(ws + WS_ACT); bf16* QKV = (bf16*)(ws + WS_QKV); bf16* AO = (bf16*)(ws + WS_AO);
+    bf16* XB = (bf16*)(ws + WS_HB); float* SSQ = (float*)(ws + WS_SSQ); bf16* ACT = (bf16*)(ws + WS_ACT); bf16* QKV = (bf16*)(ws + WS_QKV); bf16* AO = (bf16*)(ws + WS_AO);
     bf16* KV = (bf16*)(ws + WS_KV); bf16* KR = (bf16*)(ws + WS_KR); bf16* CB = (bf16*)(ws + WS_CB);
     float* RAW = (float*)(ws + WS_ACT); bf16* OG = (bf16*)(ws + WS_OG); float* LSE = (float*)(ws + WS_LSE);
     const f32x2* ROPETAB = (const f32x2*)(ws + WS_ROPE);
@@ -700,57 +737,56 @@
 
     for (int s = 0; s < 8; ++s) {
         const int layer = s >> 1, which = s & 1;
-        const float* xin = (s == 0) ? args.in[0] : X;
+        const float* xin = (s == 0) ? IN(0) : X;
         if (s == 4) {
-            PH_BEGIN norm_rows_bf16(F, X, args.in[12], HB); PH_END
-            PH_BEGIN { pg8::Gemm g{HB, (const bf16*)(ws + WS_WKV), DM, DM, DM / 2}; pg8::StaticOrder S; S.init(SEQ, NKV1, 2, F.G, bx);
+            PH_BEGIN { pg8::Gemm g{XB, (const bf16*)(ws + WS_WKV), DM, DM, DM / 2}; pg8::StaticOrder S; S.init(SEQ, NKV1, 2, F.G, bx);
                        pg8::EpiF32 E{RAW, NKV1, (size_t)SEQ * NKV1};
                        pg8::gemm_phase<pg8::EpiF32, pg8::StaticOrder, true, true>(F.lds + RING_OFF, g, S, E); } PH_END
-            PH_BEGIN latent_post<2, NKV1, true>(F, RAW, args.in[14], CB, KR, ROPETAB); PH_END
+            PH_BEGIN latent_post<2, NKV1, true>(F, RAW, IN(14), CB, KR, ROPETAB, SSQ); PH_END
             PH_BEGIN { pg8::Gemm g{CB, (const bf16*)(ws + WS_WKV + 3 * MiB), KVR, KVR, KVR}; pg8::StaticOrder S; S.init(SEQ, NUKV, 1, F.G, bx);
-                       pg8::EpiBf16 E{KV, NUKV};
+                       pg8::EpiBf16 E{KV, NUKV, nullptr, 0};
                        pg8::gemm_phase<pg8::EpiBf16, pg8::StaticOrder, true, true>(F.lds + RING_OFF, g, S, E); } PH_END
         }
-        PH_BEGIN norm_rows_bf16(F, xin, args.in[which ? 6 : 1] + (size_t)layer * DM, HB); PH_END
-        PH_BEGIN { pg8::Gemm g{HB, (const bf16*)(ws + WS_W + (size_t)s * WFFN_B), DM, DM, DM}; pg8::StaticOrder S; S.init(SEQ, NUP, 1, F.G, bx);
-                   pg8::EpiSwiGLU E{ACT, FF};
+        PH_BEGIN { pg8::Gemm g{XB, (const bf16*)(ws + WS_W + (size_t)s * WFFN_B), DM, DM, DM}; pg8::StaticOrder S; S.init(SEQ, NUP, 1, F.G, bx);
+                   pg8::Unit u0; const int fm256 = S.next(0, u0) ? (u0.pm & ~7) * 256 : 0; fill_rstd_tab(F, SSQ, fm256);
+                   pg8::EpiSwiGLU E{ACT, FF, (const LAS float*)(F.lds + TAB_OFF), fm256};
                    pg8::gemm_phase<pg8::EpiSwiGLU, pg8::StaticOrder, true, true>(F.lds + RING_OFF, g, S, E); } PH_END
         PH_BEGIN { pg8::Gemm g{ACT, (const bf16*)(ws + WS_W + (size_t)s * WFFN_B + WGU_B), FF, FF, FF}; pg8::StaticOrder S; S.init(SEQ, DM, 1, F.G, bx);
-                   pg8::EpiResid E{xin, X, DM, 0.5f};
-                   pg8::gemm_phase<pg8::EpiResid, pg8::StaticOrder, true, true>(F.lds + RING_OFF, g, S, E); } PH_END
+                   pg8::EpiResidStats E{xin, X, XB, SSQ, DM, 0.5f};
+                   pg8::gemm_phase<pg8::EpiResidStats, pg8::StaticOrder, false, true>(F.lds + RING_OFF, g, S, E); } PH_END
         if (which == 0) {
-            PH_BEGIN norm_rows_bf16(F, X, args.in[5] + (size_t)layer * DM, HB); PH_END
             if (layer < 2) {
-                PH_BEGIN { pg8::Gemm g{HB, (const bf16*)(ws + WS_WA + (size_t)layer * WA_B), DM, DM, DM}; pg8::StaticOrder S; S.init(SEQ, NQKV, 1, F.G, bx);
-                           pg8::EpiBf16 E{QKV, NQKV};
+                PH_BEGIN { pg8::Gemm g{XB, (const bf16*)(ws + WS_WA + (size_t)layer * WA_B), DM, DM, DM}; pg8::StaticOrder S; S.init(SEQ, NQKV, 1, F.G, bx);
+                           pg8::Unit u0; const int fm256 = S.next(0, u0) ? (u0.pm & ~7) * 256 : 0; fill_rstd_tab(F, SSQ, fm256);
+                           pg8::EpiBf16 E{QKV, NQKV, (const LAS float*)(F.lds + TAB_OFF), fm256};
                            pg8::gemm_phase<pg8::EpiBf16, pg8::StaticOrder, true, true>(F.lds + RING_OFF, g, S, E); } PH_END
                 PH_BEGIN attn_dilated_phase(F.lds + RING_OFF, QKV, OG, LSE, F.G, bx); PH_END
                 PH_BEGIN attn_combine_phase(F, OG, LSE, AO); PH_END
                 PH_BEGIN { pg8::Gemm g{AO, (const bf16*)(ws + WS_WA + (size_t)layer * WA_B + 24 * MiB), DM, DM, DM}; pg8::StaticOrder S; S.init(SEQ, DM, 1, F.G, bx);
-                           pg8::EpiResid E{X, X, DM, 1.0f};
-                           pg8::gemm_phase<pg8::EpiResid, pg8::StaticOrder, true, true>(F.lds + RING_OFF, g, S, E); } PH_END
+                           pg8::EpiResidStats E{X, X, XB, SSQ, DM, 1.0f};
+                           pg8::gemm_phase<pg8::EpiResidStats, pg8::StaticOrder, false, true>(F.lds + RING_OFF, g, S, E); } PH_END
             } else {
                 const int jb = layer - 2;
-                PH_BEGIN { pg8::Gemm g{HB, (const bf16*)(ws + WS_WB + (size_t)jb * WB_B), DM, DM, DM / 4}; pg8::StaticOrder S; S.init(SEQ, QLR, 4, F.G, bx);
+                PH_BEGIN { pg8::Gemm g{XB, (const bf16*)(ws + WS_WB + (size_t)jb * WB_B), DM, DM, DM / 4}; pg8::StaticOrder S; S.init(SEQ, QLR, 4, F.G, bx);
                            pg8::EpiF32 E{RAW, QLR, (size_t)SEQ * QLR};
                            pg8::gemm_phase<pg8::EpiF32, pg8::StaticOrder, true, true>(F.lds + RING_OFF, g, S, E); } PH_END
-                PH_BEGIN latent_post<4, QLR, false>(F, RAW, args.in[19] + (size_t)jb * QLR, CB, nullptr, ROPETAB); PH_END
+                PH_BEGIN latent_post<4, QLR, false>(F, RAW, IN(19) + (size_t)jb * QLR, CB, nullptr, ROPETAB, SSQ); PH_END
                 PH_BEGIN { pg8::Gemm g{CB, (const bf16*)(ws + WS_WB + (size_t)jb * WB_B + 2 * MiB), QLR, QLR, QLR}; pg8::StaticOrder S; S.init(SEQ, NQ, 1, F.G, bx);
-                           pg8::EpiBf16 E{QKV, NQ};
+                           pg8::EpiBf16 E{QKV, NQ, nullptr, 0};
                            pg8::gemm_phase<pg8::EpiBf16, pg8::StaticOrder, true, true>(F.lds + RING_OFF, g, S, E); } PH_END
                 PH_BEGIN q_rope(F, QKV, ROPETAB); PH_END
                 PH_BEGIN attn_mla_phase(F.lds + RING_OFF, QKV, KV, KR, AO, F.G, bx); PH_END
                 PH_BEGIN { pg8::Gemm g{AO, (const bf16*)(ws + WS_WB + (size_t)jb * WB_B + 8 * MiB), DM, DM, DM}; pg8::StaticOrder S; S.init(SEQ, DM, 1, F.G, bx);
-                           pg8::EpiResid E{X, X, DM, 1.0f};
-                           pg8::gemm_phase<pg8::EpiResid, pg8::StaticOrder, true, true>(F.lds + RING_OFF, g, S, E); } PH_END
+                           pg8::EpiResidStats E{X, X, XB, SSQ, DM, 1.0f};
+                           pg8::gemm_phase<pg8::EpiResidStats, pg8::StaticOrder, false, true>(F.lds + RING_OFF, g, S, E); } PH_END
             }
         }
     }
-    PH_BEGIN norm_rows_f32(F, X, args.in[22], X); PH_END
+    PH_BEGIN norm_rows_f32(F, X, IN(22), X); PH_END
 #undef PH_BEGIN
 #undef PH_END
 }
-constexpr int N_PHASES = 1 + 8 * 3 + 2 * 5 + 2 * 7 + 4 + 1;
+constexpr int N_PHASES = 1 + 8 * 2 + 2 * 4 + 2 * 6 + 3 + 1;
 
 extern "C" void kernel_launch(void* const* d_in, const int* in_sizes, int n_in, void* d_out, int out_size, void* d_ws, size_t ws_size, hipStream_t stream) {
     static int grid = 0;
@@ -764,6 +800,7 @@
             fprintf(stderr, "kernel_launch: note: occupancy query reports %d workgroups per CU\n", per_cu);
         (void)hipGetLastError();
         grid = cus;
+        if (grid != 256) { fprintf(stderr, "kernel_launch: built for a 256-CU device (one 256x256 unit per workgroup in the residual GEMM phases), found %d CUs; nothing launched\n", grid); grid = -1; return; }
     }
     if (grid < 0) return;
     if (hipMemsetAsync((char*)d_ws + WS_CTL, 0, CTL_ZERO_BYTES, stream) != hipSuccess) { fprintf(stderr, "kernel_launch: memset failed\n"); return; }
```

After: 6.579 ms. Within noise of the previous version (-1.3%).
